# Performance work log

Hardware: AMD Instinct MI355X
Metric: run time of the kernel (lower is better)

## Reference

```python
"""One inference step (DEPTH layers) of a hybrid decoder: parallel gated branches of a causal
Conformer convolution module and chunkwise multi-scale retention (RetNet), merged by per-channel
sigmoid gates and one output projection, followed by a dense squared-ReLU MLP, all with sandwich
RMSNorm (pre- and post-norm around every sub-layer).

Inputs:
  x_prompt   (BATCH, SEQ, D_MODEL)          new sequences, positions 0..SEQ-1
  x_sample   (DEC_BATCH, DEC_SEQ, D_MODEL)  new tokens at positions PAST_LEN..PAST_LEN+DEC_SEQ-1
  cache_conv (DEPTH, DEC_BATCH, CONV_WIDTH-1, CONV_DIM)            last GLU-output rows of the conv branch
  state_ret  (DEPTH, DEC_BATCH, RET_HEADS, RET_QK_DIM, RET_V_DIM)  retention recurrent state
  weights (leading DEPTH axis).
Output tuple:
  y_prompt        (BATCH, SEQ, D_MODEL)
  y_sample        (DEC_BATCH, DEC_SEQ, D_MODEL)
  new_conv_prompt (DEPTH, BATCH, CONV_WIDTH-1, CONV_DIM)
  new_ret_prompt  (DEPTH, BATCH, RET_HEADS, RET_QK_DIM, RET_V_DIM)
  new_conv_sample (DEPTH, DEC_BATCH, CONV_WIDTH-1, CONV_DIM)
  new_ret_sample  (DEPTH, DEC_BATCH, RET_HEADS, RET_QK_DIM, RET_V_DIM)
"""
import jax, jax.numpy as jnp
from jax import lax
import numpy as np

D_MODEL = 1024
BATCH = 8
SEQ = 2048
DEPTH = 1
DEC_BATCH = 128
DEC_SEQ = 1
PAST_LEN = 16384

CONV_DIM = D_MODEL // 2
CONV_WIDTH = 31
RET_HEADS = 4
RET_QK_DIM = 128
RET_V_DIM = 256
RET_QK_WIDTH = RET_HEADS * RET_QK_DIM
RET_V_WIDTH = RET_HEADS * RET_V_DIM
RET_CHUNK = 128
FFN_DIM = 4 * D_MODEL
ROPE_BASE = 10000.0
EPS = 1e-6
IN_SIZES = (CONV_DIM, CONV_DIM, RET_QK_WIDTH, RET_QK_WIDTH, RET_V_WIDTH, RET_V_WIDTH, D_MODEL, D_MODEL)
IN_COLS = sum(IN_SIZES)
IN_SPLITS = [int(s) for s in np.cumsum(IN_SIZES)[:-1]]


def rms_norm(x, w):
    xf = x.astype(jnp.float32)
    y = xf * lax.rsqrt(jnp.mean(xf * xf, axis=-1, keepdims=True) + EPS)
    return (y * w.astype(jnp.float32)).astype(x.dtype)


def layer_norm(x, w, b):
    xf = x.astype(jnp.float32)
    mu = jnp.mean(xf, axis=-1, keepdims=True)
    xc = xf - mu
    y = xc * lax.rsqrt(jnp.mean(xc * xc, axis=-1, keepdims=True) + EPS)
    return (y * w.astype(jnp.float32) + b.astype(jnp.float32)).astype(x.dtype)


def rotary(x, pos):
    half = x.shape[-1] // 2
    freqs = 1.0 / (ROPE_BASE ** jnp.linspace(0.0, 1.0, half, dtype=jnp.float32))
    ang = pos[:, None] * freqs[None, :]
    c = jnp.cos(ang)[None, :, None, :]
    s = jnp.sin(ang)[None, :, None, :]
    x1, x2 = x[..., :half], x[..., half:]
    return jnp.concatenate([x1 * c - x2 * s, x2 * c + x1 * s], axis=-1)


def log_gammas():
    return jnp.log1p(-jnp.exp2(-5.0 - jnp.arange(RET_HEADS, dtype=jnp.float32)))


def retention_chunk(S, q, k, v):
    C = q.shape[1]
    lg = log_gammas()
    idx = jnp.arange(C, dtype=jnp.float32)
    diff = idx[:, None] - idx[None, :]
    causal = diff >= 0
    expo = jnp.where(causal, diff, 0.0)
    decay = jnp.where(causal[None], jnp.exp(expo[None] * lg[:, None, None]), 0.0)
    scores = jnp.einsum('bihd,bjhd->bhij', q, k) * decay[None]
    intra = jnp.einsum('bhij,bjhe->bihe', scores, v)
    q_decay = jnp.exp((idx + 1.0)[:, None] * lg[None, :])
    cross = jnp.einsum('bihd,bhde->bihe', q, S) * q_decay[None, :, :, None]
    k_decay = jnp.exp((C - 1.0 - idx)[:, None] * lg[None, :])
    S_new = jnp.exp(C * lg)[None, :, None, None] * S + jnp.einsum(
        'bjhd,bjhe->bhde', k * k_decay[None, :, :, None], v)
    return S_new, intra + cross


def retention_scan(q, k, v, S0):
    B, T = q.shape[0], q.shape[1]
    chunk = RET_CHUNK if T % RET_CHUNK == 0 else T
    n = T // chunk

    def to_chunks(a):
        return jnp.moveaxis(a.reshape(B, n, chunk, a.shape[2], a.shape[3]), 1, 0)

    def step(S, qkv):
        qc, kc, vc = qkv
        return retention_chunk(S, qc, kc, vc)

    S_fin, o = lax.scan(step, S0, (to_chunks(q), to_chunks(k), to_chunks(v)))
    o = jnp.moveaxis(o, 0, 1).reshape(B, T, RET_HEADS, RET_V_DIM)
    return S_fin, o


def mixer(xn, conv_buf, ret_state, pos, w_in, w_dw, b_dw, conv_ln_w, conv_ln_b,
          w_conv_out, w_ret_out, w_o):
    B, T, _ = xn.shape
    proj = xn @ w_in
    a_val, a_gate, q, k, v, g, gate_a, gate_b = jnp.split(proj, IN_SPLITS, axis=-1)

    u = a_val * jax.nn.sigmoid(a_gate)
    full = jnp.concatenate([conv_buf.astype(u.dtype), u], axis=1)
    conv = lax.conv_general_dilated(
        full, w_dw[:, None, :], window_strides=(1,), padding='VALID',
        dimension_numbers=('NWC', 'WIO', 'NWC'), feature_group_count=CONV_DIM) + b_dw
    new_buf = full[:, full.shape[1] - (CONV_WIDTH - 1):]
    a_out = jax.nn.silu(layer_norm(conv, conv_ln_w, conv_ln_b)) @ w_conv_out

    qf = rotary(q.reshape(B, T, RET_HEADS, RET_QK_DIM).astype(jnp.float32), pos)
    kf = rotary(k.reshape(B, T, RET_HEADS, RET_QK_DIM).astype(jnp.float32), pos) * (RET_QK_DIM ** -0.5)
    vf = v.reshape(B, T, RET_HEADS, RET_V_DIM).astype(jnp.float32)
    S_new, o = retention_scan(qf, kf, vf, ret_state.astype(jnp.float32))
    o = o * lax.rsqrt(jnp.mean(o * o, axis=-1, keepdims=True) + EPS)
    o = o.reshape(B, T, RET_V_WIDTH).astype(xn.dtype)
    b_out = (jax.nn.silu(g) * o) @ w_ret_out

    merged = jax.nn.sigmoid(gate_a) * a_out + jax.nn.sigmoid(gate_b) * b_out
    return merged @ w_o, new_buf, S_new


def block(x, conv_buf, ret_state, pos, p):
    (n_mix_pre, n_mix_post, w_in, w_dw, b_dw, conv_ln_w, conv_ln_b, w_conv_out,
     w_ret_out, w_o, n_ffn_pre, n_ffn_post, w_up, w_down) = p
    m, new_buf, S_new = mixer(rms_norm(x, n_mix_pre), conv_buf, ret_state, pos, w_in, w_dw, b_dw,
                              conv_ln_w, conv_ln_b, w_conv_out, w_ret_out, w_o)
    h = x + rms_norm(m, n_mix_post)
    f = jnp.square(jax.nn.relu(rms_norm(h, n_ffn_pre) @ w_up)) @ w_down
    return h + rms_norm(f, n_ffn_post), new_buf, S_new


def setup_inputs(seed: int = 0) -> dict:
    key = jax.random.key(seed)
    ks = jax.random.split(key, 20)
    f32 = jnp.float32

    def nrm(k, shape, scale):
        return jax.random.normal(k, shape, f32) * scale

    def gain(k, n):
        return 1.0 + nrm(k, (DEPTH, n), 0.02)

    return {
        "x_prompt": nrm(ks[0], (BATCH, SEQ, D_MODEL), 1.0),
        "x_sample": nrm(ks[1], (DEC_BATCH, DEC_SEQ, D_MODEL), 1.0),
        "cache_conv": nrm(ks[2], (DEPTH, DEC_BATCH, CONV_WIDTH - 1, CONV_DIM), 0.5),
        "state_ret": nrm(ks[3], (DEPTH, DEC_BATCH, RET_HEADS, RET_QK_DIM, RET_V_DIM), 0.5),
        "norm_mix_pre": gain(ks[4], D_MODEL),
        "norm_mix_post": gain(ks[5], D_MODEL),
        "w_in": nrm(ks[6], (DEPTH, D_MODEL, IN_COLS), D_MODEL ** -0.5),
        "w_dw": nrm(ks[7], (DEPTH, CONV_WIDTH, CONV_DIM), CONV_WIDTH ** -0.5),
        "b_dw": nrm(ks[8], (DEPTH, CONV_DIM), 0.01),
        "conv_ln_w": gain(ks[9], CONV_DIM),
        "conv_ln_b": nrm(ks[10], (DEPTH, CONV_DIM), 0.01),
        "w_conv_out": nrm(ks[11], (DEPTH, CONV_DIM, D_MODEL), CONV_DIM ** -0.5),
        "w_ret_out": nrm(ks[12], (DEPTH, RET_V_WIDTH, D_MODEL), RET_V_WIDTH ** -0.5),
        "w_o": nrm(ks[13], (DEPTH, D_MODEL, D_MODEL), D_MODEL ** -0.5),
        "norm_ffn_pre": gain(ks[14], D_MODEL),
        "norm_ffn_post": gain(ks[15], D_MODEL),
        "w_ffn_up": nrm(ks[16], (DEPTH, D_MODEL, FFN_DIM), D_MODEL ** -0.5),
        "w_ffn_down": nrm(ks[17], (DEPTH, FFN_DIM, D_MODEL), FFN_DIM ** -0.5),
    }


def reference(x_prompt, x_sample, cache_conv, state_ret, norm_mix_pre, norm_mix_post, w_in,
              w_dw, b_dw, conv_ln_w, conv_ln_b, w_conv_out, w_ret_out, w_o, norm_ffn_pre,
              norm_ffn_post, w_ffn_up, w_ffn_down):
    B, T = x_prompt.shape[0], x_prompt.shape[1]
    Bs, Ts = x_sample.shape[0], x_sample.shape[1]
    pos_p = jnp.arange(T, dtype=jnp.float32)
    pos_s = PAST_LEN + jnp.arange(Ts, dtype=jnp.float32)
    zero_buf = jnp.zeros((B, CONV_WIDTH - 1, CONV_DIM), x_prompt.dtype)
    zero_S = jnp.zeros((B, RET_HEADS, RET_QK_DIM, RET_V_DIM), jnp.float32)

    xp, xs = x_prompt, x_sample
    conv_p, ret_p, conv_s, ret_s = [], [], [], []
    for l in range(DEPTH):
        p = (norm_mix_pre[l], norm_mix_post[l], w_in[l], w_dw[l], b_dw[l], conv_ln_w[l],
             conv_ln_b[l], w_conv_out[l], w_ret_out[l], w_o[l], norm_ffn_pre[l],
             norm_ffn_post[l], w_ffn_up[l], w_ffn_down[l])
        xp, cb, sp = block(xp, zero_buf, zero_S, pos_p, p)
        xs, cbs, ss = block(xs, cache_conv[l], state_ret[l], pos_s, p)
        conv_p.append(cb)
        ret_p.append(sp)
        conv_s.append(cbs)
        ret_s.append(ss)

    new_conv_prompt = jnp.stack(conv_p)
    new_ret_prompt = jnp.stack(ret_p)
    new_conv_sample = jnp.stack(conv_s)
    new_ret_sample = jnp.stack(ret_s)
    return (xp, xs, new_conv_prompt, new_ret_prompt, new_conv_sample, new_ret_sample)
```

## Files before the change

kernel.hip:

```cpp
#include <hip/hip_runtime.h>
#include <hip/hip_cooperative_groups.h>
#include <cstdio>
#include <cstdint>
namespace cg = cooperative_groups;

#define LAS __attribute__((address_space(3)))
typedef unsigned short bf16_t;
typedef short bf16x8 __attribute__((ext_vector_type(8)));
typedef float f32x4 __attribute__((ext_vector_type(4)));
typedef unsigned u32x4 __attribute__((ext_vector_type(4)));
typedef unsigned u32x2 __attribute__((ext_vector_type(2)));

constexpr int DM = 1024, NB = 8, SEQ = 2048, MP = NB * SEQ  , MS = 128, RT = MP + MS  ;
constexpr int CD = 512, CW = 31, NH = 4, DK = 128, DV = 256, FF = 4096, NIN = 6144;
constexpr float EPS = 1e-6f;
constexpr size_t O_NCP = (size_t)RT * DM;
constexpr size_t O_NRP = O_NCP + (size_t)NB * 30 * CD;
constexpr size_t O_NCS = O_NRP + (size_t)NB * NH * DK * DV;
constexpr size_t O_NRS = O_NCS + (size_t)MS * 30 * CD;
constexpr size_t WS_CTL = 0, WS_BAR = 4096, WS_WIN = 131072, WS_WCO = WS_WIN + (size_t)NIN * DM * 2, WS_WRO = WS_WCO + (size_t)DM * CD * 2,
                 WS_WO = WS_WRO + (size_t)DM * DM * 2, WS_WUP = WS_WO + (size_t)DM * DM * 2, WS_WDN = WS_WUP + (size_t)FF * DM * 2,
                 WS_ACT = WS_WDN + (size_t)FF * DM * 2;
constexpr size_t A_U = 0, A_Q = A_U + (size_t)RT * 512 * 2, A_K = A_Q + (size_t)RT * 512 * 2, A_V = A_K + (size_t)RT * 512 * 2,
                 A_SG = A_V + (size_t)RT * 1024 * 2, A_SA = A_SG + (size_t)RT * 1024 * 2, A_SB = A_SA + (size_t)RT * 1024 * 2,
                 A_AACT = A_SB + (size_t)RT * 1024 * 2, A_END = A_AACT + (size_t)RT * 512 * 2;
constexpr size_t A_M2 = (size_t)RT * 1024 * 2  , A_HN = 0  , A_F = 0  , A_UP = (size_t)RT * 1024 * 4;
static_assert(A_UP + (size_t)RT * FF * 2 <= A_END, "act region");
constexpr size_t WS_SSQ = WS_ACT + A_END, WS_END = WS_SSQ + (size_t)MP * 16 * 4;
constexpr size_t WS_XCH = WS_END;
constexpr size_t WS_XCHS = WS_XCH + 3 * 64 * 256 * 4 * 4;
constexpr size_t WS_WCO2 = WS_XCHS + 3 * 8 * 16 * 32 * 4;
constexpr size_t WS_END2 = WS_WCO2 + (size_t)DM * DM * 2;
constexpr size_t AA_OFF = (size_t)RT * 1024;
constexpr size_t CTL_XCNT = 20480;
constexpr size_t CTL_XCNTS = CTL_XCNT + 3 * 64 * 256;
constexpr size_t CTL_ZERO = CTL_XCNTS + 3 * 8 * 256;
static_assert(CTL_ZERO <= WS_WIN, "control words");
constexpr int LDS_BYTES = 147456;

struct Ctx {
    const float *xp, *xs, *cache_conv, *state_ret, *n_mix_pre, *n_mix_post, *w_in, *w_dw, *b_dw, *ln_w, *ln_b, *w_co, *w_ro, *w_o,
        *n_ffn_pre, *n_ffn_post, *w_up, *w_dn;
    float* out; unsigned char* ws;
};

__device__ __forceinline__ unsigned pk2(float lo, float hi) { unsigned r; asm volatile("v_cvt_pk_bf16_f32 %0, %1, %2" : "=v"(r) : "v"(lo), "v"(hi)); return r; }
__device__ __forceinline__ float bflo(unsigned w) { return __uint_as_float(w << 16); }
__device__ __forceinline__ float bfhi(unsigned w) { return __uint_as_float(w & 0xffff0000u); }
__device__ __forceinline__ float bf2f(bf16_t b) { return __uint_as_float(((unsigned)b) << 16); }
__device__ __forceinline__ float sigm(float x) { return __builtin_amdgcn_rcpf(1.0f + __expf(-x)); }
__device__ __forceinline__ float wave_sum(float v) {
#pragma unroll
    for (int o = 1; o < 64; o <<= 1) v += __shfl_xor(v, o);
    return v;
}
#define LDS_WAIT() asm volatile("s_waitcnt lgkmcnt(0)" ::: "memory")
__device__ __forceinline__ int otid() { int t = threadIdx.x; asm volatile("" : "+v"(t)); return t; }
__device__ __forceinline__ const float* xrow(const Ctx& c, int row) { return row < MP ? c.xp + (size_t)row * DM : c.xs + (size_t)(row - MP) * DM; }

namespace pg8 {
constexpr int BM = 256, BK = 64, HALF = 128, HTB = HALF * BK * 2, STAGE_BYTES = 8 * HTB, NXCD = 8, WGM = 8;
__host__ __device__ __forceinline__ int lds_byte(int r, int c) { const int st = (r >> 4) * 2 + (c >> 5), rr = r & 15, cc = c & 31, ob = rr * 64 + cc * 2; return st * 1024 + (ob ^ (((ob >> 9) & 1) << 5)); }
__host__ __device__ __forceinline__ void stage_rc(int b, int& R, int& C) { const int st = b / 1024, sb = b % 1024, swz = sb ^ (((sb >> 9) & 1) << 5); R = (st >> 1) * 16 + swz / 64; C = (st & 1) * 32 + (swz % 64) / 2; }
__host__ __device__ __forceinline__ int perm32(int rho) { const int n = rho >> 4, i = rho & 15; return 8 * (i >> 2) + 4 * n + (i & 3); }
struct Unit { int pm, pn; int sel = 0; };
struct Gemm { const bf16_t* A; const bf16_t* Bt; int M, N, K; const float* ssq = nullptr; const bf16_t* A2 = nullptr; const bf16_t* Bt2 = nullptr; int nt0 = 0; };
struct StaticOrder {
    int nM, nN, nwg, G, c;
    __device__ void init(int M, int N, int G_, int c_) { nM = M / BM; nN = N / BM; nwg = nM * nN; G = G_; c = c_; }
    __device__ bool next(int i, Unit& u) const {
        const long L = (long)i * G + c; if (L >= nwg) return false;
        int wgid = (int)L; { const int q = nwg / NXCD, r = nwg % NXCD, xcd = wgid % NXCD, off = wgid / NXCD; wgid = (xcd < r ? xcd * (q + 1) : r * (q + 1) + (xcd - r) * q) + off; }
        const int nig = WGM * nN, gid = wgid / nig, fm = gid * WGM, gsz = (nM - fm) < WGM ? (nM - fm) : WGM;
        u.pm = fm + ((wgid % nig) % gsz); u.pn = (wgid % nig) / gsz; return true;
    }
};
template <class Epi, bool ALIGN_EPI = false, bool SP2 = true, bool HNORM = false, bool P3 = false>
__device__ __forceinline__ void gemm_phase(LAS unsigned char* lds, const Gemm g, const StaticOrder& S, const Epi& E) {
    int tid_ = threadIdx.x; asm volatile("" : "+v"(tid_));
    const int tid = tid_, wid = __builtin_amdgcn_readfirstlane(tid >> 6), lane = tid & 63, wr = wid >> 2, wc = wid & 3, fr = lane & 15, fq = lane >> 4;
    const int K = g.K, nt = K / BK;
    unsigned voffA[2], voffB[2];
#pragma unroll
    for (int i = 0; i < 2; ++i) { int R, C; stage_rc(tid * 16 + i * 8192, R, C); const int Rb = (R & ~31) + perm32(R & 31);
        voffA[i] = (unsigned)(R * K + C) * 2u; voffB[i] = (unsigned)(Rb * K + C) * 2u; }
    const size_t kstep = (size_t)(BK * 2);
    const size_t hstep = (size_t)HALF * K * 2;
    const size_t tstep = 2 * hstep;
    const unsigned ldsw = (unsigned)wid * 1024u;
    const int aoff = lds_byte(wr * 64 + fr, fq * 8), boff = lds_byte(wc * 32 + fr, fq * 8);
#define PG8_SA(b, h) (((b) * 2 + (h)) * HTB)
#define PG8_SB(b, h) ((4 + (b) * 2 + (h)) * HTB)
#define PG8_STAGE(bufoff, gbase, voff) do { _Pragma("unroll") for (int _i = 0; _i < 2; ++_i) \
        __builtin_amdgcn_global_load_lds((const unsigned*)((const char*)(gbase) + (voff)[_i]), (LAS unsigned*)(lds + (bufoff) + ldsw + _i * 8192), 16, 0, 0); } while (0)
#define PG8_LDA(dst, b, h) do { _Pragma("unroll") for (int m = 0; m < 4; ++m) _Pragma("unroll") for (int k = 0; k < 2; ++k) dst[m][k] = *(const LAS bf16x8*)(lds + PG8_SA(b, h) + aoff + m * 2048 + k * 1024); } while (0)
#define PG8_LDB(dst, b, h) do { _Pragma("unroll") for (int n = 0; n < 2; ++n) _Pragma("unroll") for (int k = 0; k < 2; ++k) dst[n][k] = *(const LAS bf16x8*)(lds + PG8_SB(b, h) + boff + n * 2048 + k * 1024); } while (0)
#define PG8_MMA(ai, bj, At, Bt) do { __builtin_amdgcn_s_setprio(1); _Pragma("unroll") for (int m = 0; m < 4; ++m) _Pragma("unroll") for (int n = 0; n < 2; ++n) _Pragma("unroll") for (int k = 0; k < 2; ++k) \
        acc[ai][bj][m][n] = __builtin_amdgcn_mfma_f32_16x16x32_bf16(Bt[n][k], At[m][k], acc[ai][bj][m][n], 0, 0, 0); __builtin_amdgcn_s_setprio(0); } while (0)
#define PG8_WAIT_V(n) asm volatile("s_waitcnt vmcnt(" #n ")" ::: "memory")
#define PG8_WAIT_L(n) asm volatile("s_waitcnt lgkmcnt(" #n ")" ::: "memory")
#define PG8_BAR __builtin_amdgcn_s_barrier()
#define PG8_SCHED __builtin_amdgcn_sched_barrier(0)
    Unit cur, nxt; int ui = 0;
    if (!S.next(0, cur)) return;
    f32x4 acc[2][2][4][2];
#pragma unroll
    for (int a = 0; a < 2; ++a)
#pragma unroll
        for (int b = 0; b < 2; ++b)
#pragma unroll
            for (int m = 0; m < 4; ++m)
#pragma unroll
                for (int n = 0; n < 2; ++n) acc[a][b][m][n] = (f32x4){0.f, 0.f, 0.f, 0.f};
    bf16x8 At[4][2], B0[2][2], B1[2][2];
    const char* cA = (const char*)g.A + (size_t)cur.pm * tstep; const char* cB = (const char*)g.Bt + (size_t)cur.pn * tstep;
    LAS float* hrt = (LAS float*)(lds + STAGE_BYTES);
    if constexpr (HNORM) {
        if (tid < 256) { const float* q = g.ssq + (size_t)(cur.pm * 256 + tid) * 16; float r[4];
#pragma unroll
            for (int hh = 0; hh < 4; ++hh) { const f32x4 v = *(const f32x4*)(q + 4 * hh); r[hh] = 1.0f / sqrtf(((v.x + v.y) + (v.z + v.w)) * (1.0f / 256.0f) + 1e-6f); }
            *(LAS f32x4*)(hrt + tid * 4) = (f32x4){r[0] / r[1], r[1] / r[2], r[2] / r[3], r[3]}; }
        asm volatile("s_waitcnt vmcnt(0) lgkmcnt(0)" ::: "memory"); PG8_BAR;
    }
    if constexpr (SP2) {
        PG8_STAGE(PG8_SB(0, 0), cB, voffB); PG8_STAGE(PG8_SB(0, 1), cB + hstep, voffB); PG8_STAGE(PG8_SA(0, 0), cA, voffA); PG8_STAGE(PG8_SA(0, 1), cA + hstep, voffA);
        if (wr == 1) PG8_BAR;
        PG8_WAIT_V(2); PG8_BAR;
        PG8_STAGE(PG8_SB(1, 0), cB + kstep, voffB); PG8_STAGE(PG8_SA(1, 0), cA + kstep, voffA); PG8_STAGE(PG8_SB(1, 1), cB + hstep + kstep, voffB);
        PG8_WAIT_V(6); PG8_BAR;
    } else {
    PG8_STAGE(PG8_SB(0, 0), cB, voffB); PG8_STAGE(PG8_SA(0, 0), cA, voffA); PG8_STAGE(PG8_SB(0, 1), cB + hstep, voffB); PG8_STAGE(PG8_SA(0, 1), cA + hstep, voffA);
    if (wr == 1) PG8_BAR;
    PG8_WAIT_V(4); PG8_BAR;
    PG8_STAGE(PG8_SB(1, 0), cB + kstep, voffB); PG8_STAGE(PG8_SA(1, 0), cA + kstep, voffA); PG8_STAGE(PG8_SB(1, 1), cB + hstep + kstep, voffB);
    PG8_WAIT_V(6); PG8_BAR;
    }
    for (;;) {
        bool has_next; const char* nA; const char* nB; int ntc = nt;
        if constexpr (P3) { has_next = (ui == 0); nxt = cur; nxt.sel = 1; ntc = (ui == 0) ? g.nt0 : nt;
            nA = has_next ? (const char*)g.A2 + (size_t)cur.pm * tstep : cA; nB = has_next ? (const char*)g.Bt2 + (size_t)cur.pn * tstep : cB; }
        else { has_next = S.next(ui + 1, nxt);
            nA = has_next ? (const char*)g.A + (size_t)nxt.pm * tstep : cA; nB = has_next ? (const char*)g.Bt + (size_t)nxt.pn * tstep : cB; }
        for (int t = 0; t < ntc; t += 2) {
            const bool last = (t == ntc - 2);
            const char* a1 = cA + (size_t)(t + 1) * kstep;
            const char* a2 = last ? nA : cA + (size_t)(t + 2) * kstep; const char* b2 = last ? nB : cB + (size_t)(t + 2) * kstep;
            const char* a3 = a2 + kstep; const char* b3 = b2 + kstep;
            if constexpr (HNORM) { if ((!P3 || ui == 1) && (t == 4 || t == 8 || t == 12)) { const int hi = (t >> 2) - 1;
#pragma unroll
                for (int ai = 0; ai < 2; ++ai)
#pragma unroll
                    for (int m = 0; m < 4; ++m) { const float f = hrt[(ai * 128 + wr * 64 + m * 16 + fr) * 4 + hi];
#pragma unroll
                        for (int bj = 0; bj < 2; ++bj)
#pragma unroll
                            for (int n = 0; n < 2; ++n) acc[ai][bj][m][n] *= f; } } }
            if constexpr (SP2) {
            PG8_LDB(B0, 0, 0); PG8_LDB(B1, 0, 1); PG8_SCHED; PG8_LDA(At, 0, 0); PG8_STAGE(PG8_SA(1, 1), a1 + hstep, voffA);
            PG8_WAIT_V(8); PG8_WAIT_L(0); PG8_BAR; PG8_MMA(0, 0, At, B0); PG8_MMA(0, 1, At, B1); PG8_BAR; PG8_SCHED;
            PG8_LDA(At, 0, 1); PG8_STAGE(PG8_SB(0, 0), b2, voffB); PG8_STAGE(PG8_SB(0, 1), b2 + hstep, voffB); PG8_STAGE(PG8_SA(0, 0), a2, voffA);
            PG8_WAIT_V(8); PG8_WAIT_L(0); PG8_BAR; PG8_MMA(1, 0, At, B0); PG8_MMA(1, 1, At, B1); PG8_BAR; PG8_SCHED;
            PG8_LDB(B0, 1, 0); PG8_LDB(B1, 1, 1); PG8_SCHED; PG8_LDA(At, 1, 0); PG8_STAGE(PG8_SA(0, 1), a2 + hstep, voffA);
            PG8_WAIT_V(8); PG8_WAIT_L(0); PG8_BAR; PG8_MMA(0, 0, At, B0); PG8_MMA(0, 1, At, B1); PG8_BAR; PG8_SCHED;
            PG8_LDA(At, 1, 1); PG8_STAGE(PG8_SB(1, 0), b3, voffB); PG8_STAGE(PG8_SB(1, 1), b3 + hstep, voffB); PG8_STAGE(PG8_SA(1, 0), a3, voffA);
            PG8_WAIT_V(8); PG8_WAIT_L(0); PG8_BAR; PG8_MMA(1, 0, At, B0); PG8_MMA(1, 1, At, B1); PG8_BAR; PG8_SCHED;
            } else {
            PG8_LDB(B0, 0, 0); PG8_SCHED; PG8_LDA(At, 0, 0); PG8_STAGE(PG8_SA(1, 1), a1 + hstep, voffA);
            PG8_WAIT_L(8); PG8_BAR; PG8_WAIT_L(0); PG8_MMA(0, 0, At, B0); PG8_BAR; PG8_SCHED;
            PG8_LDB(B1, 0, 1); PG8_STAGE(PG8_SB(0, 0), b2, voffB);
            PG8_BAR; PG8_WAIT_L(0); PG8_MMA(0, 1, At, B1); PG8_BAR;
            PG8_LDA(At, 0, 1); PG8_STAGE(PG8_SA(0, 0), a2, voffA);
            PG8_BAR; PG8_WAIT_L(0); PG8_MMA(1, 0, At, B0); PG8_BAR; PG8_SCHED;
            PG8_STAGE(PG8_SB(0, 1), b2 + hstep, voffB);
            PG8_WAIT_V(6); PG8_BAR; PG8_MMA(1, 1, At, B1); PG8_BAR;
            PG8_LDB(B0, 1, 0); PG8_SCHED; PG8_LDA(At, 1, 0); PG8_STAGE(PG8_SA(0, 1), a2 + hstep, voffA);
            PG8_WAIT_L(8); PG8_BAR; PG8_WAIT_L(0); PG8_MMA(0, 0, At, B0); PG8_BAR; PG8_SCHED;
            PG8_LDB(B1, 1, 1); PG8_STAGE(PG8_SB(1, 0), b3, voffB);
            PG8_BAR; PG8_WAIT_L(0); PG8_MMA(0, 1, At, B1); PG8_BAR;
            PG8_LDA(At, 1, 1); PG8_STAGE(PG8_SA(1, 0), a3, voffA);
            PG8_BAR; PG8_WAIT_L(0); PG8_MMA(1, 0, At, B0); PG8_BAR; PG8_SCHED;
            PG8_STAGE(PG8_SB(1, 1), b3 + hstep, voffB);
            PG8_WAIT_V(6); PG8_BAR; PG8_MMA(1, 1, At, B1); PG8_BAR;
            }
        }
        if constexpr (HNORM) { if (!P3 || ui == 1) {
#pragma unroll
            for (int ai = 0; ai < 2; ++ai)
#pragma unroll
                for (int m = 0; m < 4; ++m) { const float f = hrt[(ai * 128 + wr * 64 + m * 16 + fr) * 4 + 3];
#pragma unroll
                    for (int bj = 0; bj < 2; ++bj)
#pragma unroll
                        for (int n = 0; n < 2; ++n) acc[ai][bj][m][n] *= f; } } }
        if constexpr (ALIGN_EPI) { if (wr == 0) PG8_BAR; }
        if constexpr (!Epi::AFTER_DRAIN) E(acc, cur, wr, wc, fr, fq);
        if (!has_next) break;
#pragma unroll
        for (int a = 0; a < 2; ++a)
#pragma unroll
            for (int b = 0; b < 2; ++b)
#pragma unroll
                for (int m = 0; m < 4; ++m)
#pragma unroll
                    for (int n = 0; n < 2; ++n) acc[a][b][m][n] = (f32x4){0.f, 0.f, 0.f, 0.f};
        cur = nxt; cA = nA; cB = nB; ++ui;
        if constexpr (ALIGN_EPI) { if (wr == 1) PG8_BAR; }
    }
    PG8_WAIT_V(0);
    if constexpr (!ALIGN_EPI) { if (wr == 0) PG8_BAR; }
    PG8_BAR;
    if constexpr (Epi::AFTER_DRAIN) E.fused(acc, cur, wr, wc, fr, fq, lds, tid);
#undef PG8_SA
#undef PG8_SB
#undef PG8_STAGE
#undef PG8_LDA
#undef PG8_LDB
#undef PG8_MMA
#undef PG8_WAIT_V
#undef PG8_WAIT_L
#undef PG8_BAR
#undef PG8_SCHED
}
}

enum { EK_IN = 0, EK_CO, EK_RO, EK_WO, EK_UP, EK_DN };

template <int KIND>
__device__ __forceinline__ void epi8(const Ctx& c, int row, int col, f32x4 v0, f32x4 v1) {
    unsigned char* act = c.ws + WS_ACT;
    if constexpr (KIND == EK_IN) {
        if (col < 1024) {
            u32x2 w; w.x = pk2(v0[0] * sigm(v0[1]), v0[2] * sigm(v0[3])); w.y = pk2(v1[0] * sigm(v1[1]), v1[2] * sigm(v1[3]));
            *(u32x2*)((bf16_t*)(act + A_U) + (size_t)row * 512 + (col >> 1)) = w;
        } else if (col < 2048) {
            const bool isk = col >= 1536; const int cc = col - (isk ? 1536 : 1024), h = cc >> 7, i0 = (cc & 127) >> 1;
            const float pos = row < MP ? (float)(row & (SEQ - 1)) : 16384.0f;
            const float sc = isk ? 0.08838834764831845f : 1.0f;
            const float* freq = (const float*)(c.ws + WS_CTL + 256);
            const f32x4 fv = *(const f32x4*)(freq + i0);
            float x1[4] = {v0[0], v0[2], v1[0], v1[2]}, x2[4] = {v0[1], v0[3], v1[1], v1[3]}, o1[4], o2[4];
#pragma unroll
            for (int p = 0; p < 4; ++p) {
                const float ang = pos * fv[p];
                const double a = (double)ang; const double n = rint(a * 0.15915494309189535);
                const float r = (float)(a - n * 6.283185307179586);
                const float sn = __sinf(r) * sc, cs = __cosf(r) * sc;
                o1[p] = x1[p] * cs - x2[p] * sn; o2[p] = x2[p] * cs + x1[p] * sn;
            }
            bf16_t* dst = (bf16_t*)(act + (isk ? A_K : A_Q)) + (size_t)row * 512 + h * 128 + i0;
            u32x2 w1, w2; w1.x = pk2(o1[0], o1[1]); w1.y = pk2(o1[2], o1[3]); w2.x = pk2(o2[0], o2[1]); w2.y = pk2(o2[2], o2[3]);
            *(u32x2*)dst = w1; *(u32x2*)(dst + 64) = w2;
        } else {
            const int seg = (col - 2048) >> 10, cc = (col - 2048) & 1023;
            float f[8] = {v0[0], v0[1], v0[2], v0[3], v1[0], v1[1], v1[2], v1[3]};
            if (seg == 1) {
#pragma unroll
                for (int j = 0; j < 8; ++j) f[j] = f[j] * sigm(f[j]);
            } else if (seg >= 2) {
#pragma unroll
                for (int j = 0; j < 8; ++j) f[j] = sigm(f[j]);
            }
            u32x4 w; w.x = pk2(f[0], f[1]); w.y = pk2(f[2], f[3]); w.z = pk2(f[4], f[5]); w.w = pk2(f[6], f[7]);
            *(u32x4*)((bf16_t*)(act + A_V + (size_t)seg * ((size_t)RT * 1024 * 2)) + (size_t)row * 1024 + cc) = w;
        }
    } else if constexpr (KIND == EK_CO) {
        u32x4* p = (u32x4*)((bf16_t*)(act + A_SA) + (size_t)row * 1024 + col); const u32x4 g = *p;
        u32x4 w; w.x = pk2(v0[0] * bflo(g.x), v0[1] * bfhi(g.x)); w.y = pk2(v0[2] * bflo(g.y), v0[3] * bfhi(g.y));
        w.z = pk2(v1[0] * bflo(g.z), v1[1] * bfhi(g.z)); w.w = pk2(v1[2] * bflo(g.w), v1[3] * bfhi(g.w));
        *p = w;
    } else if constexpr (KIND == EK_RO) {
        const u32x4 t = *(const u32x4*)((bf16_t*)(act + A_SA) + (size_t)row * 1024 + col);
        u32x4* p = (u32x4*)((bf16_t*)(act + A_SB) + (size_t)row * 1024 + col); const u32x4 g = *p;
        u32x4 w; w.x = pk2(bflo(t.x) + v0[0] * bflo(g.x), bfhi(t.x) + v0[1] * bfhi(g.x)); w.y = pk2(bflo(t.y) + v0[2] * bflo(g.y), bfhi(t.y) + v0[3] * bfhi(g.y));
        w.z = pk2(bflo(t.z) + v1[0] * bflo(g.z), bfhi(t.z) + v1[1] * bfhi(g.z)); w.w = pk2(bflo(t.w) + v1[2] * bflo(g.w), bfhi(t.w) + v1[3] * bfhi(g.w));
        *p = w;
    } else if constexpr (KIND == EK_WO) {
        u32x4 w; w.x = pk2(v0[0], v0[1]); w.y = pk2(v0[2], v0[3]); w.z = pk2(v1[0], v1[1]); w.w = pk2(v1[2], v1[3]);
        *(u32x4*)((bf16_t*)(act + A_M2) + (size_t)row * DM + col) = w;
    } else if constexpr (KIND == EK_UP) {
        float f[8] = {v0[0], v0[1], v0[2], v0[3], v1[0], v1[1], v1[2], v1[3]};
#pragma unroll
        for (int j = 0; j < 8; ++j) { const float r = fmaxf(f[j], 0.f); f[j] = r * r; }
        u32x4 w; w.x = pk2(f[0], f[1]); w.y = pk2(f[2], f[3]); w.z = pk2(f[4], f[5]); w.w = pk2(f[6], f[7]);
        *(u32x4*)((bf16_t*)(act + A_UP) + (size_t)row * FF + col) = w;
    } else {
        u32x4 w; w.x = pk2(v0[0], v0[1]); w.y = pk2(v0[2], v0[3]); w.z = pk2(v1[0], v1[1]); w.w = pk2(v1[2], v1[3]);
        *(u32x4*)((bf16_t*)(act + A_F) + (size_t)row * DM + col) = w;
    }
}

template <int KIND> struct Epi {
    static constexpr bool AFTER_DRAIN = false;
    Ctx c;
    __device__ __forceinline__ void operator()(const f32x4 (&acc)[2][2][4][2], const pg8::Unit& u, int wr, int wc, int fr, int fq) const {
#pragma unroll
        for (int ai = 0; ai < 2; ++ai)
#pragma unroll
            for (int m = 0; m < 4; ++m) {
                const int row = u.pm * 256 + ai * 128 + wr * 64 + m * 16 + fr;
#pragma unroll
                for (int bj = 0; bj < 2; ++bj) epi8<KIND>(c, row, u.pn * 256 + bj * 128 + wc * 32 + 8 * fq, acc[ai][bj][m][0], acc[ai][bj][m][1]);
            }
    }
};

__device__ __forceinline__ void row_rms_exchange(const Ctx& c, int set, const f32x4 (&v)[2][2][4][2], const pg8::Unit& u, int wr, int wc, int fr, int fq, LAS unsigned char* lds, int tid) {
    LAS float* P = (LAS float*)lds;
    LAS float* S = (LAS float*)(lds + 8192);
    unsigned* slots = (unsigned*)(c.ws + WS_XCH) + (size_t)set * 64 * 256 * 4;
    unsigned* cnt = (unsigned*)(c.ws + WS_CTL + CTL_XCNT) + (size_t)(set * 64 + u.pm) * 64;
#pragma unroll
    for (int ai = 0; ai < 2; ++ai)
#pragma unroll
        for (int m = 0; m < 4; ++m) {
            float q = 0.f;
#pragma unroll
            for (int bj = 0; bj < 2; ++bj)
#pragma unroll
                for (int n = 0; n < 2; ++n) { const f32x4 x = v[ai][bj][m][n]; q += (x[0] * x[0] + x[1] * x[1]) + (x[2] * x[2] + x[3] * x[3]); }
            q += __shfl_xor(q, 16); q += __shfl_xor(q, 32);
            if (fq == 0) P[(ai * 128 + wr * 64 + m * 16 + fr) * 4 + wc] = q;
        }
    __syncthreads();
    if (tid < 256) {
        const float t = (P[tid * 4 + 0] + P[tid * 4 + 1]) + (P[tid * 4 + 2] + P[tid * 4 + 3]);
        __hip_atomic_store(slots + ((size_t)(u.pm * 256 + tid) * 4 + u.pn), __float_as_uint(t), __ATOMIC_RELAXED, __HIP_MEMORY_SCOPE_AGENT);
    }
    asm volatile("s_waitcnt vmcnt(0)" ::: "memory");
    __syncthreads();
    if (tid == 0) {
        __hip_atomic_fetch_add(cnt, 1u, __ATOMIC_RELAXED, __HIP_MEMORY_SCOPE_AGENT);
        unsigned sp = 0;
        while (__hip_atomic_load(cnt, __ATOMIC_RELAXED, __HIP_MEMORY_SCOPE_AGENT) < 4u) { __builtin_amdgcn_s_sleep(1); if (++sp > (1u << 22)) break; }
        __builtin_amdgcn_fence(__ATOMIC_ACQUIRE, "agent");
        asm volatile("s_waitcnt vmcnt(0)" ::: "memory");
    }
    __syncthreads();
    if (tid < 256) {
        const unsigned* sl = slots + (size_t)(u.pm * 256 + tid) * 4;
        float t = 0.f;
#pragma unroll
        for (int k = 0; k < 4; ++k) t += __uint_as_float(__hip_atomic_load(sl + k, __ATOMIC_RELAXED, __HIP_MEMORY_SCOPE_AGENT));
        S[tid] = 1.0f / sqrtf(t * (1.0f / DM) + EPS);
    }
    __syncthreads();
}
struct EpiWoFused {
    static constexpr bool AFTER_DRAIN = true;
    Ctx c;
    __device__ __forceinline__ void fused(f32x4 (&acc)[2][2][4][2], const pg8::Unit& u, int wr, int wc, int fr, int fq, LAS unsigned char* lds, int tid) const {
        row_rms_exchange(c, 1, acc, u, wr, wc, fr, fq, lds, tid);
        const LAS float* S = (const LAS float*)(lds + 8192);
        bf16_t* MB = (bf16_t*)(c.ws + WS_ACT + A_M2); bf16_t* HN = (bf16_t*)(c.ws + WS_ACT + A_HN);
#pragma unroll
        for (int bj = 0; bj < 2; ++bj) {
            const int col = u.pn * 256 + bj * 128 + wc * 32 + 8 * fq;
            const f32x4 g0 = *(const f32x4*)(c.n_mix_post + col), g1 = *(const f32x4*)(c.n_mix_post + col + 4);
#pragma unroll
            for (int ai = 0; ai < 2; ++ai)
#pragma unroll
                for (int m = 0; m < 4; ++m) { const int rl = ai * 128 + wr * 64 + m * 16 + fr; const float rs = S[rl]; const size_t ro = (size_t)(u.pm * 256 + rl) * DM + col;
                    const f32x4 x0 = __builtin_nontemporal_load((const f32x4*)(c.xp + ro)), x1 = __builtin_nontemporal_load((const f32x4*)(c.xp + ro + 4));
                    const f32x4 h0 = x0 + acc[ai][bj][m][0] * rs * g0, h1 = x1 + acc[ai][bj][m][1] * rs * g1;
                    acc[ai][bj][m][0] = h0; acc[ai][bj][m][1] = h1;
                    u32x4 w; w.x = pk2(h0[0], h0[1]); w.y = pk2(h0[2], h0[3]); w.z = pk2(h1[0], h1[1]); w.w = pk2(h1[2], h1[3]);
                    *(u32x4*)(MB + ro) = w; }
        }
        row_rms_exchange(c, 2, acc, u, wr, wc, fr, fq, lds, tid);
#pragma unroll
        for (int bj = 0; bj < 2; ++bj) {
            const int col = u.pn * 256 + bj * 128 + wc * 32 + 8 * fq;
            const f32x4 g0 = *(const f32x4*)(c.n_ffn_pre + col), g1 = *(const f32x4*)(c.n_ffn_pre + col + 4);
#pragma unroll
            for (int ai = 0; ai < 2; ++ai)
#pragma unroll
                for (int m = 0; m < 4; ++m) { const int rl = ai * 128 + wr * 64 + m * 16 + fr; const float rs = S[rl]; const size_t ro = (size_t)(u.pm * 256 + rl) * DM + col;
                    const f32x4 a = acc[ai][bj][m][0] * rs * g0, b = acc[ai][bj][m][1] * rs * g1;
                    u32x4 w; w.x = pk2(a[0], a[1]); w.y = pk2(a[2], a[3]); w.z = pk2(b[0], b[1]); w.w = pk2(b[2], b[3]);
                    *(u32x4*)(HN + ro) = w; }
        }
    }
};

__device__ __forceinline__ float small_rms_exchange(const Ctx& c, int set, int mt, int ng, int lane, const f32x4& s0, const f32x4& s1) {
    const int fr = lane & 15, fq = lane >> 4;
    unsigned* slots = (unsigned*)(c.ws + WS_XCHS) + (size_t)((set * 8 + mt) * 16) * 32;
    unsigned* cnt = (unsigned*)(c.ws + WS_CTL + CTL_XCNTS) + (size_t)(set * 8 + mt) * 64;
    float q = ((s0[0] * s0[0] + s0[1] * s0[1]) + (s0[2] * s0[2] + s0[3] * s0[3])) + ((s1[0] * s1[0] + s1[1] * s1[1]) + (s1[2] * s1[2] + s1[3] * s1[3]));
    q += __shfl_xor(q, 16); q += __shfl_xor(q, 32);
    if (fq == 0) __hip_atomic_store(slots + fr * 32 + ng, __float_as_uint(q), __ATOMIC_RELAXED, __HIP_MEMORY_SCOPE_AGENT);
    asm volatile("s_waitcnt vmcnt(0)" ::: "memory");
    if (lane == 0) {
        __hip_atomic_fetch_add(cnt, 1u, __ATOMIC_RELAXED, __HIP_MEMORY_SCOPE_AGENT);
        unsigned sp = 0;
        while (__hip_atomic_load(cnt, __ATOMIC_RELAXED, __HIP_MEMORY_SCOPE_AGENT) < 32u) { __builtin_amdgcn_s_sleep(1); if (++sp > (1u << 22)) break; }
    }
    __builtin_amdgcn_fence(__ATOMIC_ACQUIRE, "agent");
    asm volatile("s_waitcnt vmcnt(0)" ::: "memory");
    float t = 0.f;
#pragma unroll
    for (int k = 0; k < 8; ++k) t += __uint_as_float(__hip_atomic_load(slots + fr * 32 + fq * 8 + k, __ATOMIC_RELAXED, __HIP_MEMORY_SCOPE_AGENT));
    t += __shfl_xor(t, 16); t += __shfl_xor(t, 32);
    return 1.0f / sqrtf(t * (1.0f / DM) + EPS);
}
template <int KIND>
__device__ __forceinline__ void small_fused(const Ctx& c, int mt, int ng, int lane, f32x4 s0, f32x4 s1) {
    const int fr = lane & 15, fq = lane >> 4, col = ng * 32 + 8 * fq;
    const size_t ro = (size_t)(MP + mt * 16 + fr) * DM + col;
    bf16_t* MB = (bf16_t*)(c.ws + WS_ACT + A_M2);
    if constexpr (KIND == EK_WO) {
        const float rs = small_rms_exchange(c, 0, mt, ng, lane, s0, s1);
        const float* xr = c.xs + (size_t)(mt * 16 + fr) * DM + col;
        const f32x4 g0 = *(const f32x4*)(c.n_mix_post + col), g1 = *(const f32x4*)(c.n_mix_post + col + 4);
        const f32x4 h0 = *(const f32x4*)xr + s0 * rs * g0, h1 = *(const f32x4*)(xr + 4) + s1 * rs * g1;
        u32x4 w; w.x = pk2(h0[0], h0[1]); w.y = pk2(h0[2], h0[3]); w.z = pk2(h1[0], h1[1]); w.w = pk2(h1[2], h1[3]);
        *(u32x4*)(MB + ro) = w;
        const float rs2 = small_rms_exchange(c, 1, mt, ng, lane, h0, h1);
        const f32x4 p0 = *(const f32x4*)(c.n_ffn_pre + col), p1 = *(const f32x4*)(c.n_ffn_pre + col + 4);
        const f32x4 a = h0 * rs2 * p0, b = h1 * rs2 * p1;
        u32x4 v; v.x = pk2(a[0], a[1]); v.y = pk2(a[2], a[3]); v.z = pk2(b[0], b[1]); v.w = pk2(b[2], b[3]);
        *(u32x4*)((bf16_t*)(c.ws + WS_ACT + A_HN) + ro) = v;
    } else {
        const float rs = small_rms_exchange(c, 2, mt, ng, lane, s0, s1);
        const u32x4 hw = *(const u32x4*)(MB + ro);
        const f32x4 h0 = {bflo(hw.x), bfhi(hw.x), bflo(hw.y), bfhi(hw.y)}, h1 = {bflo(hw.z), bfhi(hw.z), bflo(hw.w), bfhi(hw.w)};
        const f32x4 g0 = *(const f32x4*)(c.n_ffn_post + col), g1 = *(const f32x4*)(c.n_ffn_post + col + 4);
        float* p = c.out + ro;
        *(f32x4*)p = h0 + s0 * rs * g0; *(f32x4*)(p + 4) = h1 + s1 * rs * g1;
    }
}

struct EpiDnFused {
    static constexpr bool AFTER_DRAIN = true;
    Ctx c;
    __device__ __forceinline__ void fused(const f32x4 (&acc)[2][2][4][2], const pg8::Unit& u, int wr, int wc, int fr, int fq, LAS unsigned char* lds, int tid) const {
        row_rms_exchange(c, 0, acc, u, wr, wc, fr, fq, lds, tid);
        const LAS float* S = (const LAS float*)(lds + 8192);
#pragma unroll
        for (int bj = 0; bj < 2; ++bj) {
            const int col = u.pn * 256 + bj * 128 + wc * 32 + 8 * fq;
            const f32x4 g0 = *(const f32x4*)(c.n_ffn_post + col), g1 = *(const f32x4*)(c.n_ffn_post + col + 4);
#pragma unroll
            for (int ai = 0; ai < 2; ++ai)
#pragma unroll
                for (int m = 0; m < 4; ++m) { const int rl = ai * 128 + wr * 64 + m * 16 + fr; const float rs = S[rl];
                    float* p = c.out + (size_t)(u.pm * 256 + rl) * DM + col;
                    const u32x4 hw = __builtin_nontemporal_load((const u32x4*)((const bf16_t*)(c.ws + WS_ACT + A_M2) + (size_t)(u.pm * 256 + rl) * DM + col));
                    const f32x4 h0 = {bflo(hw.x), bfhi(hw.x), bflo(hw.y), bfhi(hw.y)}, h1 = {bflo(hw.z), bfhi(hw.z), bflo(hw.w), bfhi(hw.w)};
                    __builtin_nontemporal_store(h0 + acc[ai][bj][m][0] * rs * g0, (f32x4*)p); __builtin_nontemporal_store(h1 + acc[ai][bj][m][1] * rs * g1, (f32x4*)(p + 4)); }
        }
    }
};

struct EpiP3 {
    static constexpr bool AFTER_DRAIN = false;
    Ctx c;
    __device__ __forceinline__ void operator()(const f32x4 (&acc)[2][2][4][2], const pg8::Unit& u, int wr, int wc, int fr, int fq) const {
        if (u.sel == 0) { Epi<EK_CO> e{c}; e(acc, u, wr, wc, fr, fq); } else { Epi<EK_RO> e{c}; e(acc, u, wr, wc, fr, fq); }
    }
};

template <int KIND, int N, int K, int NI, class BigEpi = Epi<KIND>, bool ALIGN = false, bool HNORM = false, bool DO_BIG = true, bool DO_SMALL = true, int LDA = K, int LDB = K, bool P3 = false>
__device__ __forceinline__ void gemm_all(const Ctx& c, LAS unsigned char* lds, const bf16_t* A, const bf16_t* Bt, const bf16_t* A2 = nullptr, const bf16_t* Bt2 = nullptr) {
    {
    if constexpr (DO_BIG) {
    pg8::StaticOrder S; S.init(MP, N, gridDim.x, blockIdx.x);
    BigEpi E{c};
    pg8::Gemm g{A, Bt, MP, N, K, (const float*)(c.ws + WS_SSQ), A2, Bt2, CD / 64};
    pg8::gemm_phase<BigEpi, ALIGN, true, HNORM, P3>(lds, g, S, E);
    __syncthreads();
    }
    if constexpr (DO_SMALL) {
    const int tid = otid(), wid = __builtin_amdgcn_readfirstlane(tid >> 6), lane = tid & 63, fr = lane & 15, fq = lane >> 4;
    LAS f32x4* red = (LAS f32x4*)lds;
    constexpr int nitems = 8 * (N / 32), kw = K / 8, KS = kw / 32, KB = KS > 4 ? 4 : KS;
    const unsigned toff = (unsigned)((fr * LDA + wid * kw + 8 * fq) * 2);
    const unsigned tb0 = (unsigned)((pg8::perm32(fr) * LDB + wid * kw + 8 * fq) * 2), tb1 = (unsigned)((pg8::perm32(16 + fr) * LDB + wid * kw + 8 * fq) * 2);
    for (int base = blockIdx.x * NI; base < nitems; base += gridDim.x * NI) {
        f32x4 a0[NI], a1[NI];
#pragma unroll
        for (int q = 0; q < NI; ++q) { a0[q] = (f32x4){0.f, 0.f, 0.f, 0.f}; a1[q] = (f32x4){0.f, 0.f, 0.f, 0.f}; }
#pragma unroll 1
        for (int k0 = 0; k0 < KS; k0 += KB) {
            bf16x8 af[NI][KB], b0[NI][KB], b1[NI][KB];
#pragma unroll
            for (int q = 0; q < NI; ++q) { const int item = base + q, mt = item & 7, ng = item >> 3;
                const char* ap = (const char*)(A + (size_t)(MP + mt * 16) * LDA) + (size_t)k0 * 64; const char* bp = (const char*)(Bt + (size_t)(ng * 32) * LDB) + (size_t)k0 * 64;
#pragma unroll
                for (int ks = 0; ks < KB; ++ks) { af[q][ks] = *(const bf16x8*)(ap + ks * 64 + toff); b0[q][ks] = *(const bf16x8*)(bp + ks * 64 + tb0); b1[q][ks] = *(const bf16x8*)(bp + ks * 64 + tb1); } }
#pragma unroll
            for (int q = 0; q < NI; ++q)
#pragma unroll
                for (int ks = 0; ks < KB; ++ks) { a0[q] = __builtin_amdgcn_mfma_f32_16x16x32_bf16(b0[q][ks], af[q][ks], a0[q], 0, 0, 0); a1[q] = __builtin_amdgcn_mfma_f32_16x16x32_bf16(b1[q][ks], af[q][ks], a1[q], 0, 0, 0); }
        }
#pragma unroll
        for (int q = 0; q < NI; ++q) { red[((q * 8 + wid) * 2 + 0) * 64 + lane] = a0[q]; red[((q * 8 + wid) * 2 + 1) * 64 + lane] = a1[q]; }
        __syncthreads();
        if (wid < NI && base + wid < nitems) {
            f32x4 s0 = red[((wid * 8) * 2 + 0) * 64 + lane], s1 = red[((wid * 8) * 2 + 1) * 64 + lane];
#pragma unroll
            for (int w = 1; w < 8; ++w) { s0 += red[((wid * 8 + w) * 2 + 0) * 64 + lane]; s1 += red[((wid * 8 + w) * 2 + 1) * 64 + lane]; }
            const int item = base + wid, mt = item & 7, ng = item >> 3;
            if constexpr (KIND == EK_WO || KIND == EK_DN) small_fused<KIND>(c, mt, ng, lane, s0, s1);
            else epi8<KIND>(c, MP + mt * 16 + fr, ng * 32 + 8 * fq, s0, s1);
        }
        __syncthreads();
    }
    }
    }
}

__device__ __forceinline__ int map_in(int n) {
    if (n < 512) return 2 * n;
    if (n < 1024) return 2 * (n - 512) + 1;
    if (n < 2048) { const int base = n < 1536 ? 1024 : 1536, cc = n - base, h = cc >> 7, d = cc & 127; return base + h * 128 + 2 * (d & 63) + (d >> 6); }
    return n;
}
struct WItem { const float* W; bf16_t* WT; int K, N, r; bool mapin; int ld; };
__device__ __forceinline__ void wt_load(const WItem& w, int lane, f32x4 (&v)[8]) {
    const int nblk = w.N / 32, kb = w.r / nblk, nb = w.r % nblk, k0 = 64 * kb, n0 = 32 * nb, kr = lane >> 3, seg = lane & 7;
    const float* wp = w.W + (size_t)(k0 + kr) * w.N + n0 + seg * 4;
#pragma unroll
    for (int i = 0; i < 8; ++i) v[i] = __builtin_nontemporal_load((const f32x4*)(wp + (size_t)(8 * i) * w.N));
}
__device__ __forceinline__ void wt_finish(const WItem& w, int lane, const f32x4 (&v)[8], LAS float* scr) {
    const int nblk = w.N / 32, kb = w.r / nblk, nb = w.r % nblk, k0 = 64 * kb, n0 = 32 * nb, kr = lane >> 3, seg = lane & 7;
#pragma unroll
    for (int i = 0; i < 8; ++i) { LAS float* d = scr + (8 * i + kr) * 33 + seg * 4; d[0] = v[i][0]; d[1] = v[i][1]; d[2] = v[i][2]; d[3] = v[i][3]; }
    LDS_WAIT();
    const int ch = lane & 7;
#pragma unroll
    for (int j = 0; j < 4; ++j) { const int n = (lane >> 3) + 8 * j; const LAS float* s = scr + (8 * ch) * 33 + n;
        u32x4 o; o.x = pk2(s[0 * 33], s[1 * 33]); o.y = pk2(s[2 * 33], s[3 * 33]); o.z = pk2(s[4 * 33], s[5 * 33]); o.w = pk2(s[6 * 33], s[7 * 33]);
        const int dn = w.mapin ? map_in(n0 + n) : (n0 + n);
        *(u32x4*)(w.WT + (size_t)dn * w.ld + k0 + 8 * ch) = o; }
    LDS_WAIT();
}
constexpr int WI_IN = (DM / 64) * (NIN / 32);
constexpr int WI_CO = (CD / 64) * (DM / 32), WI_RO = (DM / 64) * (DM / 32), WI_O = WI_RO, WI_UP = (DM / 64) * (FF / 32), WI_DN = (FF / 64) * (DM / 32);
constexpr int WI_TOTAL = WI_IN + WI_CO + WI_RO + WI_O + WI_UP + WI_DN;

__device__ __forceinline__ void wt_pair(const Ctx& c, int p, int lane, LAS float* scr) {
    int r = 2 * p; WItem w;
    if (r < WI_IN) { w.W = c.w_in; w.WT = (bf16_t*)(c.ws + WS_WIN); w.K = DM; w.N = NIN; w.mapin = true; w.ld = DM; }
    else if ((r -= WI_IN) < WI_CO) { w.W = c.w_co; w.WT = (bf16_t*)(c.ws + WS_WCO2); w.K = CD; w.N = DM; w.mapin = false; w.ld = DM; }
    else if ((r -= WI_CO) < WI_RO) { w.W = c.w_ro; w.WT = (bf16_t*)(c.ws + WS_WRO); w.K = DM; w.N = DM; w.mapin = false; w.ld = DM; }
    else if ((r -= WI_RO) < WI_O) { w.W = c.w_o; w.WT = (bf16_t*)(c.ws + WS_WO); w.K = DM; w.N = DM; w.mapin = false; w.ld = DM; }
    else if ((r -= WI_O) < WI_UP) { w.W = c.w_up; w.WT = (bf16_t*)(c.ws + WS_WUP); w.K = DM; w.N = FF; w.mapin = false; w.ld = DM; }
    else { r -= WI_UP; w.W = c.w_dn; w.WT = (bf16_t*)(c.ws + WS_WDN); w.K = FF; w.N = DM; w.mapin = false; w.ld = FF; }
    WItem w1 = w; w.r = r; w1.r = r + 1;
    f32x4 va[8], vb[8];
    wt_load(w, lane, va); wt_load(w1, lane, vb);
    wt_finish(w, lane, va, scr); wt_finish(w1, lane, vb, scr);
}
__device__ __forceinline__ void rms_rows4_to_bf16(const Ctx& c, int row0, int stride, const float* w, bf16_t* XN, int lane) {
    f32x4 v[4][4];
#pragma unroll
    for (int r = 0; r < 4; ++r) { const int row = row0 + r * stride;
        if (row < RT) { const float* x = xrow(c, row);
#pragma unroll
            for (int j = 0; j < 4; ++j) v[r][j] = __builtin_nontemporal_load((const f32x4*)x + 64 * j + lane); } }
#pragma unroll
    for (int r = 0; r < 4; ++r) { const int row = row0 + r * stride;
        if (row < RT) { float s = 0.f;
#pragma unroll
            for (int j = 0; j < 4; ++j) s += (v[r][j].x * v[r][j].x + v[r][j].y * v[r][j].y) + (v[r][j].z * v[r][j].z + v[r][j].w * v[r][j].w);
            const float rs = 1.0f / sqrtf(wave_sum(s) * (1.0f / DM) + EPS);
#pragma unroll
            for (int j = 0; j < 4; ++j) { const f32x4 g = *((const f32x4*)w + 64 * j + lane);
                u32x2 p; p.x = pk2(v[r][j].x * rs * g.x, v[r][j].y * rs * g.y); p.y = pk2(v[r][j].z * rs * g.z, v[r][j].w * rs * g.w);
                *((u32x2*)(XN + (size_t)row * DM) + 64 * j + lane) = p; } } }
}
__device__ __forceinline__ void phase0(const Ctx& c, LAS unsigned char* lds) {
    const int tid = otid(), wid = __builtin_amdgcn_readfirstlane(tid >> 6), lane = tid & 63;
    if (blockIdx.x == 0 && tid < 64) {
        const float xi = (float)tid / 63.0f;
        const float p = (float)exp((double)xi * 9.210340371976184);
        ((float*)(c.ws + WS_CTL + 256))[tid] = 1.0f / p;
    }
    LAS float* scr = (LAS float*)(lds + wid * 16384);
    const int gw = blockIdx.x * 8 + wid, NGW = gridDim.x * 8;
    bf16_t* XN = (bf16_t*)c.out;
    for (int row = gw; row < RT; row += 4 * NGW) rms_rows4_to_bf16(c, row, NGW, c.n_mix_pre, XN, lane);
    for (int p = gw; p < WI_IN / 2; p += NGW) wt_pair(c, p, lane, scr);
}

__device__ __forceinline__ void ret_prompt_item(const Ctx& c, LAS unsigned char* lds, int item) {
    const int tid = otid(), wid = __builtin_amdgcn_readfirstlane(tid >> 6), lane = tid & 63, fr = lane & 15, fq = lane >> 4;
    const int s = item & 3, h = (item >> 2) & 3, b = item >> 4;
    const float l2g = log2f(1.0f - exp2f(-5.0f - (float)h));
    unsigned char* act = c.ws + WS_ACT;
    const bf16_t* Q = (const bf16_t*)(act + A_Q); const bf16_t* Kg = (const bf16_t*)(act + A_K); const bf16_t* V = (const bf16_t*)(act + A_V); bf16_t* OB = (bf16_t*)c.out;
    float* SSQ = (float*)(c.ws + WS_SSQ);
    constexpr int LD = 136;
    LAS bf16_t* sQ = (LAS bf16_t*)lds; LAS bf16_t* sK = sQ + 128 * LD; LAS bf16_t* sKT = sK + 128 * LD; LAS bf16_t* sVT = sKT + 128 * LD; LAS bf16_t* sST = sVT + 64 * LD;
    for (int i = tid; i < 64 * LD / 2; i += 512) ((LAS unsigned*)sST)[i] = 0u;
    f32x4 Sacc[4];
#pragma unroll
    for (int e = 0; e < 4; ++e) Sacc[e] = (f32x4){0.f, 0.f, 0.f, 0.f};
    const float gC = exp2f(128.0f * l2g);
    const int il = 16 * wid + fr;
    u32x4 rq[4], rk[4]; unsigned kv[16], vv[8]; u32x2 sgv[4], sgc[4];
    const bf16_t* SGp = (const bf16_t*)(act + A_SG);
    const int dp = tid & 63, ep = tid & 31, jgv = tid >> 5;
    const int jgk = wid;
    const unsigned toq = (unsigned)(((tid >> 4) * 512 + (tid & 15) * 8) * 2);
    const unsigned tok = (unsigned)(2 * dp * 2);
    const unsigned tov = (unsigned)(((jgv * 8) * 1024 + 2 * ep) * 2);
    const unsigned tosg = (unsigned)((il * 1024 + 4 * fq) * 2);
#define RET_LOAD(CH) do { const size_t r0_ = (size_t)b * SEQ + (size_t)(CH) * 128; \
        const char* qb_ = (const char*)(Q + r0_ * 512 + h * 128); const char* kb_ = (const char*)(Kg + r0_ * 512 + h * 128); \
        const char* kt_ = (const char*)(Kg + (r0_ + jgk * 16) * 512 + h * 128); const char* vb_ = (const char*)(V + r0_ * 1024 + h * 256 + s * 64); \
        _Pragma("unroll") for (int i = 0; i < 4; ++i) { rq[i] = *(const u32x4*)(qb_ + (size_t)i * 32768 + toq); rk[i] = *(const u32x4*)(kb_ + (size_t)i * 32768 + toq); } \
        _Pragma("unroll") for (int jj = 0; jj < 16; ++jj) kv[jj] = *(const unsigned*)(kt_ + (size_t)jj * 1024 + tok); \
        _Pragma("unroll") for (int jj = 0; jj < 8; ++jj) vv[jj] = *(const unsigned*)(vb_ + (size_t)jj * 2048 + tov); \
        const char* sg_ = (const char*)(SGp + r0_ * 1024 + h * 256 + s * 64); \
        _Pragma("unroll") for (int et = 0; et < 4; ++et) sgv[et] = *(const u32x2*)(sg_ + (size_t)et * 32 + tosg); } while (0)
    RET_LOAD(0);
    for (int ch = 0; ch < SEQ / 128; ++ch) {
        const size_t r0 = (size_t)b * SEQ + (size_t)ch * 128;
#pragma unroll
        for (int i = 0; i < 4; ++i) { const int id = tid + 512 * i, row = id >> 4, cq = id & 15;
            *(LAS u32x4*)(sQ + row * LD + cq * 8) = rq[i]; *(LAS u32x4*)(sK + row * LD + cq * 8) = rk[i]; }
        {
            unsigned lo[8], hi[8];
#pragma unroll
            for (int jj = 0; jj < 16; jj += 2) {
                const float d0 = exp2f((float)(127 - (jgk * 16 + jj)) * l2g), d1 = exp2f((float)(127 - (jgk * 16 + jj + 1)) * l2g);
                lo[jj >> 1] = pk2(bflo(kv[jj]) * d0, bflo(kv[jj + 1]) * d1); hi[jj >> 1] = pk2(bfhi(kv[jj]) * d0, bfhi(kv[jj + 1]) * d1);
            }
            LAS u32x4* p0 = (LAS u32x4*)(sKT + (2 * dp) * LD + jgk * 16); LAS u32x4* p1 = (LAS u32x4*)(sKT + (2 * dp + 1) * LD + jgk * 16);
            p0[0] = (u32x4){lo[0], lo[1], lo[2], lo[3]}; p0[1] = (u32x4){lo[4], lo[5], lo[6], lo[7]};
            p1[0] = (u32x4){hi[0], hi[1], hi[2], hi[3]}; p1[1] = (u32x4){hi[4], hi[5], hi[6], hi[7]};
        }
        {
            u32x4 lo, hi;
            lo.x = (vv[0] & 0xffffu) | (vv[1] << 16); lo.y = (vv[2] & 0xffffu) | (vv[3] << 16); lo.z = (vv[4] & 0xffffu) | (vv[5] << 16); lo.w = (vv[6] & 0xffffu) | (vv[7] << 16);
            hi.x = (vv[0] >> 16) | (vv[1] & 0xffff0000u); hi.y = (vv[2] >> 16) | (vv[3] & 0xffff0000u); hi.z = (vv[4] >> 16) | (vv[5] & 0xffff0000u); hi.w = (vv[6] >> 16) | (vv[7] & 0xffff0000u);
            *(LAS u32x4*)(sVT + (2 * ep) * LD + jgv * 8) = lo; *(LAS u32x4*)(sVT + (2 * ep + 1) * LD + jgv * 8) = hi;
        }
#pragma unroll
        for (int et = 0; et < 4; ++et) sgc[et] = sgv[et];
        if (ch + 1 < SEQ / 128) RET_LOAD(ch + 1);
        __syncthreads();
        bf16x8 qf[4];
#pragma unroll
        for (int ks = 0; ks < 4; ++ks) qf[ks] = *(const LAS bf16x8*)(sQ + il * LD + ks * 32 + fq * 8);
        f32x4 sc[8];
#pragma unroll
        for (int jp = 0; jp < 8; jp += 2) {
            bf16x8 kf[2][4];
#pragma unroll
            for (int t = 0; t < 2; ++t)
#pragma unroll
                for (int ks = 0; ks < 4; ++ks) kf[t][ks] = *(const LAS bf16x8*)(sK + ((jp + t) * 16 + fr) * LD + ks * 32 + fq * 8);
#pragma unroll
            for (int t = 0; t < 2; ++t) { sc[jp + t] = (f32x4){0.f, 0.f, 0.f, 0.f};
#pragma unroll
                for (int ks = 0; ks < 4; ++ks) sc[jp + t] = __builtin_amdgcn_mfma_f32_16x16x32_bf16(kf[t][ks], qf[ks], sc[jp + t], 0, 0, 0); }
        }
        __syncthreads();
#pragma unroll
        for (int jt = 0; jt < 8; ++jt) { float pv[4];
#pragma unroll
            for (int jj = 0; jj < 4; ++jj) { const int df = il - (jt * 16 + 4 * fq + jj); pv[jj] = df >= 0 ? sc[jt][jj] * exp2f((float)df * l2g) : 0.f; }
            u32x2 w; w.x = pk2(pv[0], pv[1]); w.y = pk2(pv[2], pv[3]);
            *(LAS u32x2*)(sK + il * LD + jt * 16 + 4 * fq) = w; }
        LDS_WAIT(); __builtin_amdgcn_wave_barrier();
        f32x4 o[4];
#pragma unroll
        for (int ep2 = 0; ep2 < 4; ep2 += 2) {
            bf16x8 sf[2][4];
#pragma unroll
            for (int t = 0; t < 2; ++t)
#pragma unroll
                for (int ks = 0; ks < 4; ++ks) sf[t][ks] = *(const LAS bf16x8*)(sST + ((ep2 + t) * 16 + fr) * LD + ks * 32 + fq * 8);
#pragma unroll
            for (int t = 0; t < 2; ++t) { o[ep2 + t] = (f32x4){0.f, 0.f, 0.f, 0.f};
#pragma unroll
                for (int ks = 0; ks < 4; ++ks) o[ep2 + t] = __builtin_amdgcn_mfma_f32_16x16x32_bf16(sf[t][ks], qf[ks], o[ep2 + t], 0, 0, 0); }
        }
        const float qd = exp2f((float)(il + 1) * l2g);
#pragma unroll
        for (int et = 0; et < 4; ++et) { o[et] *= qd; Sacc[et] *= gC; }
#pragma unroll
        for (int k2 = 0; k2 < 4; k2 += 2) {
            bf16x8 pf[2], kf[2], vf[2][4];
#pragma unroll
            for (int t = 0; t < 2; ++t) { const int ks = k2 + t;
                pf[t] = *(const LAS bf16x8*)(sK + il * LD + ks * 32 + fq * 8); kf[t] = *(const LAS bf16x8*)(sKT + il * LD + ks * 32 + fq * 8);
#pragma unroll
                for (int et = 0; et < 4; ++et) vf[t][et] = *(const LAS bf16x8*)(sVT + (et * 16 + fr) * LD + ks * 32 + fq * 8); }
#pragma unroll
            for (int t = 0; t < 2; ++t)
#pragma unroll
                for (int et = 0; et < 4; ++et) { o[et] = __builtin_amdgcn_mfma_f32_16x16x32_bf16(vf[t][et], pf[t], o[et], 0, 0, 0);
                    Sacc[et] = __builtin_amdgcn_mfma_f32_16x16x32_bf16(kf[t], vf[t][et], Sacc[et], 0, 0, 0); }
        }
        float ss = 0.f;
#pragma unroll
        for (int et = 0; et < 4; ++et) { ss += (o[et][0] * o[et][0] + o[et][1] * o[et][1]) + (o[et][2] * o[et][2] + o[et][3] * o[et][3]);
            u32x2 w; w.x = pk2(o[et][0] * bflo(sgc[et].x), o[et][1] * bfhi(sgc[et].x)); w.y = pk2(o[et][2] * bflo(sgc[et].y), o[et][3] * bfhi(sgc[et].y));
            *(u32x2*)(OB + (r0 + il) * 1024 + h * 256 + s * 64 + et * 16 + 4 * fq) = w; }
        ss += __shfl_xor(ss, 16); ss += __shfl_xor(ss, 32);
        if (fq == 0) SSQ[(r0 + il) * 16 + h * 4 + s] = ss;
        __syncthreads();
#pragma unroll
        for (int et = 0; et < 4; ++et) { u32x2 w; w.x = pk2(Sacc[et][0], Sacc[et][1]); w.y = pk2(Sacc[et][2], Sacc[et][3]);
            *(LAS u32x2*)(sST + (et * 16 + fr) * LD + 16 * wid + 4 * fq) = w; }
    }
    float* nrp = c.out + O_NRP + ((size_t)(b * NH + h) * DK) * DV + s * 64;
#pragma unroll
    for (int et = 0; et < 4; ++et)
#pragma unroll
        for (int jj = 0; jj < 4; ++jj) nrp[(size_t)(16 * wid + 4 * fq + jj) * DV + et * 16 + fr] = Sacc[et][jj];
    __syncthreads();
#undef RET_LOAD
}

__device__ __forceinline__ float block_sum(float v, LAS float* red, int tid) {
    v = wave_sum(v);
    __syncthreads();
    if ((tid & 63) == 0) red[tid >> 6] = v;
    __syncthreads();
    float t = 0.f;
#pragma unroll
    for (int w = 0; w < 8; ++w) t += red[w];
    return t;
}

__device__ __forceinline__ void ret_sample_item(const Ctx& c, LAS unsigned char* lds, int item) {
    const int tid = otid(), b = item >> 2, h = item & 3, row = MP + b;
    unsigned char* act = c.ws + WS_ACT;
    const bf16_t* Q = (const bf16_t*)(act + A_Q) + (size_t)row * 512 + h * 128; const bf16_t* Kg = (const bf16_t*)(act + A_K) + (size_t)row * 512 + h * 128;
    const bf16_t* V = (const bf16_t*)(act + A_V) + (size_t)row * 1024 + h * 256; bf16_t* OB = (bf16_t*)c.out + (size_t)row * 1024 + h * 256;
    LAS float* sq = (LAS float*)lds; LAS float* sk = sq + 128; LAS float* red = sk + 128; LAS float* part = red + 16;
    if (tid < 128) sq[tid] = bf2f(Q[tid]); else if (tid < 256) sk[tid - 128] = bf2f(Kg[tid - 128]);
    __syncthreads();
    const float g = 1.0f - exp2f(-5.0f - (float)h);
    const int e4 = (tid & 63) * 4, dg = tid >> 6;
    const u32x2 vw = *(const u32x2*)(V + e4);
    const f32x4 vv = {bflo(vw.x), bfhi(vw.x), bflo(vw.y), bfhi(vw.y)};
    const float* Sin = c.state_ret + ((size_t)(b * NH + h) * DK + dg * 16) * DV + e4;
    float* Sout = c.out + O_NRS + ((size_t)(b * NH + h) * DK + dg * 16) * DV + e4;
    f32x4 oa = {0.f, 0.f, 0.f, 0.f};
    f32x4 sv[16];
#pragma unroll
    for (int dd = 0; dd < 16; ++dd) sv[dd] = __builtin_nontemporal_load((const f32x4*)(Sin + (size_t)dd * DV));
#pragma unroll
    for (int dd = 0; dd < 16; ++dd) { const float kd = sk[dg * 16 + dd], qd = sq[dg * 16 + dd];
        const f32x4 sn = sv[dd] * g + vv * kd; __builtin_nontemporal_store(sn, (f32x4*)(Sout + (size_t)dd * DV)); oa += sn * qd; }
    *(LAS f32x4*)(part + dg * 256 + e4) = oa;
    __syncthreads();
    float ov = 0.f;
    if (tid < 256) {
#pragma unroll
        for (int w = 0; w < 8; ++w) ov += part[w * 256 + tid];
    }
    const float tot = block_sum(ov * ov, red, tid);
    const float rs = 1.0f / sqrtf(tot * (1.0f / DV) + EPS);
    if (tid < 256) OB[tid] = (bf16_t)(pk2(bf2f(((const bf16_t*)(act + A_SG))[(size_t)row * 1024 + h * 256 + tid]) * ov * rs, 0.f) & 0xffffu);
    __syncthreads();
}

__device__ __forceinline__ void conv_prompt_item(const Ctx& c, LAS unsigned char* lds, int item) {
    const int tid = otid(), wid = tid >> 6, lane = tid & 63, b = item >> 6, t0 = (item & 63) * 32;
    unsigned char* act = c.ws + WS_ACT;
    const bf16_t* U = (const bf16_t*)(act + A_U) + (size_t)b * SEQ * 512; bf16_t* AA = (bf16_t*)c.out + AA_OFF + (size_t)b * SEQ * 1024;
    LAS bf16_t* sU = (LAS bf16_t*)lds; LAS float* sC = (LAS float*)(lds + 63488);
    {
        u32x4 uv[8];
#pragma unroll
        for (int i = 0; i < 8; ++i) { const int id = tid + 512 * i, lr = id >> 6, cq = id & 63, t = t0 - 30 + lr;
            uv[i] = (u32x4){0u, 0u, 0u, 0u}; if (t >= 0 && lr < 62) uv[i] = __builtin_nontemporal_load((const u32x4*)(U + (size_t)t * 512 + cq * 8)); }
#pragma unroll
        for (int i = 0; i < 8; ++i) { const int id = tid + 512 * i, lr = id >> 6, cq = id & 63;
            if (lr < 62) *(LAS u32x4*)(sU + lr * 512 + cq * 8) = uv[i]; }
    }
    float wreg[CW];
#pragma unroll
    for (int w = 0; w < CW; ++w) wreg[w] = c.w_dw[w * CD + tid];
    const float bias = c.b_dw[tid];
    __syncthreads();
#pragma unroll 1
    for (int tb = 0; tb < 4; ++tb) {
        float a[8];
#pragma unroll
        for (int o = 0; o < 8; ++o) a[o] = bias;
#pragma unroll
        for (int k = 0; k < 38; ++k) { const float u = bf2f(sU[(tb * 8 + k) * 512 + tid]);
#pragma unroll
            for (int o = 0; o < 8; ++o) { const int w = k - o; if (w >= 0 && w < CW) a[o] += u * wreg[w]; } }
#pragma unroll
        for (int o = 0; o < 8; ++o) sC[(tb * 8 + o) * 512 + tid] = a[o];
    }
    __syncthreads();
    const f32x4 g0 = *(const f32x4*)(c.ln_w + lane * 4), g1 = *(const f32x4*)(c.ln_w + 256 + lane * 4), b0 = *(const f32x4*)(c.ln_b + lane * 4), b1 = *(const f32x4*)(c.ln_b + 256 + lane * 4);
    for (int rr = wid; rr < 32; rr += 8) {
        f32x4 x0 = *(const LAS f32x4*)(sC + rr * 512 + lane * 4), x1 = *(const LAS f32x4*)(sC + rr * 512 + 256 + lane * 4);
        const float mean = wave_sum((x0.x + x0.y) + (x0.z + x0.w) + (x1.x + x1.y) + (x1.z + x1.w)) * (1.0f / CD);
        x0 -= mean; x1 -= mean;
        const float var = wave_sum((x0.x * x0.x + x0.y * x0.y) + (x0.z * x0.z + x0.w * x0.w) + (x1.x * x1.x + x1.y * x1.y) + (x1.z * x1.z + x1.w * x1.w)) * (1.0f / CD);
        const float rstd = 1.0f / sqrtf(var + EPS);
        f32x4 y0 = x0 * rstd * g0 + b0, y1 = x1 * rstd * g1 + b1;
#pragma unroll
        for (int j = 0; j < 4; ++j) { y0[j] = y0[j] * sigm(y0[j]); y1[j] = y1[j] * sigm(y1[j]); }
        u32x2 w0, w1; w0.x = pk2(y0.x, y0.y); w0.y = pk2(y0.z, y0.w); w1.x = pk2(y1.x, y1.y); w1.y = pk2(y1.z, y1.w);
        bf16_t* dst = AA + (size_t)(t0 + rr) * 1024;
        *(u32x2*)(dst + lane * 4) = w0; *(u32x2*)(dst + 256 + lane * 4) = w1;
    }
    if (t0 == SEQ - 32) {
        float* ncp = c.out + O_NCP + (size_t)b * 30 * CD;
        for (int id = tid; id < 30 * CD; id += 512) ncp[id] = bf2f(sU[(32 + (id >> 9)) * 512 + (id & 511)]);
    }
    __syncthreads();
}

__device__ __forceinline__ void conv_sample_item(const Ctx& c, LAS unsigned char* lds, int b) {
    const int tid = otid();
    unsigned char* act = c.ws + WS_ACT;
    LAS float* red = (LAS float*)lds;
    const float* cache = c.cache_conv + (size_t)b * 30 * CD; float* ncs = c.out + O_NCS + (size_t)b * 30 * CD;
    float acc = c.b_dw[tid];
#pragma unroll 1
    for (int w0 = 0; w0 < 30; w0 += 10) {
        float cv[10], wv[10];
#pragma unroll
        for (int w = 0; w < 10; ++w) { cv[w] = __builtin_nontemporal_load(cache + (w0 + w) * CD + tid); wv[w] = c.w_dw[(w0 + w) * CD + tid]; }
#pragma unroll
        for (int w = 0; w < 10; ++w) { acc += cv[w] * wv[w]; if (w0 + w >= 1) __builtin_nontemporal_store(cv[w], ncs + (w0 + w - 1) * CD + tid); }
    }
    const float u = bf2f(((const bf16_t*)(act + A_U))[(size_t)(MP + b) * 512 + tid]);
    acc += u * c.w_dw[30 * CD + tid]; ncs[29 * CD + tid] = u;
    const float mean = block_sum(acc, red, tid) * (1.0f / CD);
    const float d = acc - mean;
    const float var = block_sum(d * d, red, tid) * (1.0f / CD);
    float y = d * (1.0f / sqrtf(var + EPS)) * c.ln_w[tid] + c.ln_b[tid];
    y = y * sigm(y);
    ((bf16_t*)c.out + AA_OFF)[(size_t)(MP + b) * 1024 + tid] = (bf16_t)(pk2(y, 0.f) & 0xffffu);
    __syncthreads();
}

__device__ __forceinline__ void phase2(const Ctx& c, LAS unsigned char* lds, int rep) {
    for (int it = blockIdx.x; it < NB * NH * 4; it += gridDim.x) { const int x = it & 7, j = it >> 3; ret_prompt_item(c, lds, (x * 4 + (j >> 2)) * 4 + (j & 3)); }
    unsigned* counter = (unsigned*)(c.ws + WS_CTL) + rep;
    LAS int* sItem = (LAS int*)(lds + LDS_BYTES - 16);
    constexpr int N_CONV = MP / 32, N_RS = MS * NH, N_CS = MS, N_WQ = (WI_TOTAL - WI_IN) / 16, NTOT = N_CONV + N_RS + N_CS + N_WQ;
    static_assert((WI_TOTAL - WI_IN) % 16 == 0, "weight queue items");
    unsigned nxt = 0u;
    if (threadIdx.x == 0) nxt = atomicAdd(counter, 1u);
    for (;;) {
        if (threadIdx.x == 0) { *sItem = (int)nxt; nxt = atomicAdd(counter, 1u); }
        __syncthreads();
        const int it = __builtin_amdgcn_readfirstlane(*sItem);
        __syncthreads();
        if (it >= NTOT) break;
        if (it < N_CS) conv_sample_item(c, lds, it);
        else if (it < N_CS + N_CONV) conv_prompt_item(c, lds, it - N_CS);
        else if (it < N_CS + N_CONV + N_RS) ret_sample_item(c, lds, it - N_CS - N_CONV);
        else { const int t_ = otid(); const int wv = __builtin_amdgcn_readfirstlane(t_ >> 6);
            wt_pair(c, WI_IN / 2 + (it - N_CS - N_CONV - N_RS) * 8 + wv, t_ & 63, (LAS float*)(lds + wv * 16384)); __syncthreads(); }
    }
}

__device__ __forceinline__ void phase2b(const Ctx& c) {
    const int t_ = otid(); const int lane = t_ & 63, gw = blockIdx.x * 8 + (t_ >> 6), NGW = gridDim.x * 8;
    unsigned char* act = c.ws + WS_ACT;
    const float* SSQ = (const float*)(c.ws + WS_SSQ);
    for (int row0 = gw; row0 < RT; row0 += 4 * NGW) {
        u32x4 a[4][2], o[4][2]; float rs[4];
#pragma unroll
        for (int r = 0; r < 4; ++r) { const int row = row0 + r * NGW; rs[r] = 1.0f;
            if (row < RT) {
                const u32x4* sg = (const u32x4*)((bf16_t*)(act + A_SG) + (size_t)row * 1024 + lane * 16);
                const u32x4* ov = (const u32x4*)((const bf16_t*)c.out + (size_t)row * 1024 + lane * 16);
#pragma unroll
                for (int j = 0; j < 2; ++j) { a[r][j] = __builtin_nontemporal_load(sg + j); o[r][j] = __builtin_nontemporal_load(ov + j); }
                if (row < MP) { const f32x4 q = *(const f32x4*)(SSQ + (size_t)row * 16 + (lane >> 4) * 4); rs[r] = 1.0f / sqrtf(((q.x + q.y) + (q.z + q.w)) * (1.0f / DV) + EPS); }
            } }
#pragma unroll
        for (int r = 0; r < 4; ++r) { const int row = row0 + r * NGW;
            if (row < RT) { u32x4* dg = (u32x4*)((bf16_t*)(act + A_SG) + (size_t)row * 1024 + lane * 16); const float k = rs[r];
#pragma unroll
                for (int j = 0; j < 2; ++j) { const u32x4 x = a[r][j], y = o[r][j]; u32x4 w;
                    w.x = pk2(bflo(x.x) * bflo(y.x) * k, bfhi(x.x) * bfhi(y.x) * k); w.y = pk2(bflo(x.y) * bflo(y.y) * k, bfhi(x.y) * bfhi(y.y) * k);
                    w.z = pk2(bflo(x.z) * bflo(y.z) * k, bfhi(x.z) * bfhi(y.z) * k); w.w = pk2(bflo(x.w) * bflo(y.w) * k, bfhi(x.w) * bfhi(y.w) * k);
                    dg[j] = w; } } }
    }
}


#define XB_TMO      128
#define XB_XCNT(j)  (256  + 64 * (j))
#define XB_XSUB(j)  (1280 + 64 * (j))
#define XB_XGEN(j)  (2304 + 64 * (j))
#define XB_TOP      3328
#define XB_TOPGEN   3392
#define XCD_BAR_WORDS 3456
#define XB_SPIN_CAP (1u << 22)
__device__ __forceinline__ unsigned xb_ld(unsigned* p)              { return __hip_atomic_load(p, __ATOMIC_RELAXED, __HIP_MEMORY_SCOPE_AGENT); }
__device__ __forceinline__ unsigned xb_add(unsigned* p, unsigned v) { return __hip_atomic_fetch_add(p, v, __ATOMIC_RELAXED, __HIP_MEMORY_SCOPE_AGENT); }
__device__ __forceinline__ unsigned xb_xcc_id() { return (unsigned)__builtin_amdgcn_s_getreg((3 << 11) | 20) & 0xFu; }
#define XB_SPIN(cond, bar) do { unsigned _sp = 0; while (cond) { __builtin_amdgcn_s_sleep(1); \
    if ((++_sp & 255u) == 0u) { if (xb_ld(&(bar)[XB_TMO])) break; if (_sp > XB_SPIN_CAP) { atomicAdd(&(bar)[XB_TMO], 1u); break; } } } } while (0)
struct XcdBarrier { unsigned* bar; unsigned x; volatile LAS unsigned* st; };
__device__ __forceinline__ XcdBarrier xcd_barrier_post(unsigned* bar, volatile LAS unsigned* st) {
    XcdBarrier b; b.bar = bar; b.x = xb_xcc_id(); b.st = st;
    if (threadIdx.x == 0) (void)xb_add(&bar[XB_XCNT(b.x)], 1u);
    return b;
}
__device__ __forceinline__ void xcd_barrier_complete(unsigned* bar, unsigned x, unsigned& nloc, unsigned& nx) {
    const unsigned G = gridDim.x * gridDim.y * gridDim.z;
    unsigned sum, cnt, mine, sp = 0u;
    for (;;) {
        sum = 0u; cnt = 0u; mine = 0u;
#pragma unroll
        for (unsigned j = 0; j < 16; ++j) { const unsigned c = xb_ld(&bar[XB_XCNT(j)]); sum += c; cnt += (c > 0u) ? 1u : 0u; mine = (j == x) ? c : mine; }
        if (sum == G) break;
        __builtin_amdgcn_s_sleep(1);
        if ((++sp & 255u) == 0u) { if (xb_ld(&bar[XB_TMO])) break; if (sp > XB_SPIN_CAP) { atomicAdd(&bar[XB_TMO], 1u); break; } }
    }
    nloc = mine > 0u ? mine : 1u; nx = cnt > 0u ? cnt : 1u;
}
__device__ __forceinline__ void xcd_barrier(const XcdBarrier& b) {
    asm volatile("s_waitcnt vmcnt(0)" ::: "memory");
    __syncthreads();
    if (threadIdx.x == 0) {
        unsigned* bar = b.bar;
        __builtin_amdgcn_s_waitcnt(0);
        unsigned nloc = b.st[0], nx = b.st[1];
        if (nloc == 0u) { xcd_barrier_complete(bar, b.x, nloc, nx); b.st[0] = nloc; b.st[1] = nx; }
        const unsigned old = xb_add(&bar[XB_XSUB(b.x)], 1u);
        const unsigned gen = old / nloc;
        if (old + 1u == (gen + 1u) * nloc) {
            __builtin_amdgcn_fence(__ATOMIC_RELEASE, "agent");
            asm volatile("s_waitcnt vmcnt(0)" ::: "memory");
            const unsigned og = xb_add(&bar[XB_TOP], 1u);
            const unsigned tg = og / nx;
            if (og + 1u == (tg + 1u) * nx) xb_add(&bar[XB_TOPGEN], 1u);
            else XB_SPIN(xb_ld(&bar[XB_TOPGEN]) == tg, bar);
            __builtin_amdgcn_fence(__ATOMIC_ACQUIRE, "agent");
            xb_add(&bar[XB_XGEN(b.x)], 1u);
            asm volatile("s_waitcnt vmcnt(0)" ::: "memory");
        } else {
            XB_SPIN(xb_ld(&bar[XB_XGEN(b.x)]) == gen, bar);
            __builtin_amdgcn_fence(__ATOMIC_ACQUIRE, "agent");
            asm volatile("s_waitcnt vmcnt(0)" ::: "memory");
        }
    }
    __syncthreads();
}

__global__ void __launch_bounds__(512) fwd_megakernel(Ctx c) {
    extern __shared__ __attribute__((aligned(16))) unsigned char smem[];
    LAS unsigned char* lds = (LAS unsigned char*)smem;
    cg::grid_group grid = cg::this_grid();
    unsigned char* act = c.ws + WS_ACT;
    volatile LAS unsigned* xst = (volatile LAS unsigned*)(lds + LDS_BYTES - 32);
    if (threadIdx.x == 0) { xst[0] = 0u; xst[1] = 0u; }
    __syncthreads();
    const XcdBarrier xb = xcd_barrier_post((unsigned*)(c.ws + WS_BAR), xst);
    phase0(c, lds);
    if (c.ws == nullptr) grid.sync();
    xcd_barrier(xb);
    gemm_all<EK_IN, NIN, DM, 3, Epi<EK_IN>, true>(c, lds, (const bf16_t*)c.out, (const bf16_t*)(c.ws + WS_WIN));
    xcd_barrier(xb);
    phase2(c, lds, 0);
    xcd_barrier(xb);
    {
        const bf16_t* AAC = (const bf16_t*)c.out + AA_OFF; const bf16_t* WCO = (const bf16_t*)(c.ws + WS_WCO2);
        const bf16_t* OG = (const bf16_t*)c.out; const bf16_t* WRO = (const bf16_t*)(c.ws + WS_WRO);
        gemm_all<EK_RO, DM, DM, 1, EpiP3, true, true, true, false, DM, DM, true>(c, lds, AAC, WCO, OG, WRO);
        gemm_all<EK_CO, DM, CD, 1, Epi<EK_CO>, false, false, false, true, DM, DM>(c, lds, AAC, WCO);
        gemm_all<EK_RO, DM, DM, 1, Epi<EK_RO>, false, false, false, true>(c, lds, OG, WRO);
    }
    xcd_barrier(xb);
    gemm_all<EK_WO, DM, DM, 1, EpiWoFused>(c, lds, (const bf16_t*)(act + A_SB), (const bf16_t*)(c.ws + WS_WO));
    xcd_barrier(xb);
    gemm_all<EK_UP, FF, DM, 4, Epi<EK_UP>, true>(c, lds, (const bf16_t*)(act + A_HN), (const bf16_t*)(c.ws + WS_WUP));
    xcd_barrier(xb);
    gemm_all<EK_DN, DM, FF, 1, EpiDnFused>(c, lds, (const bf16_t*)(act + A_UP), (const bf16_t*)(c.ws + WS_WDN));
}

extern "C" void kernel_launch(void* const* d_in, const int* in_sizes, int n_in, void* d_out, int out_size, void* d_ws, size_t ws_size, hipStream_t stream) {
    static int grid_blocks = 0;
    if (!grid_blocks) {
        if (n_in != 18 || ws_size < WS_END2) { fprintf(stderr, "kernel_launch: unexpected n_in %d / ws_size %zu (need %zu)\n", n_in, ws_size, (size_t)WS_END2); grid_blocks = -1; return; }
        int dev = 0, cus = 0, per_cu = 0;
        hipGetDevice(&dev);
        hipDeviceGetAttribute(&cus, hipDeviceAttributeMultiprocessorCount, dev);
        if (hipFuncSetAttribute((const void*)fwd_megakernel, hipFuncAttributeMaxDynamicSharedMemorySize, LDS_BYTES) != hipSuccess) fprintf(stderr, "kernel_launch: hipFuncSetAttribute failed\n");
        hipOccupancyMaxActiveBlocksPerMultiprocessor(&per_cu, (const void*)fwd_megakernel, 512, LDS_BYTES);
        (void)hipGetLastError();
        if (per_cu < 1) { fprintf(stderr, "kernel_launch: occupancy query says %d blocks per CU\n", per_cu); per_cu = 1; }
        grid_blocks = cus * per_cu; if (grid_blocks > 256) grid_blocks = 256;
    }
    if (grid_blocks < 0) return;
    (void)hipMemsetAsync((char*)d_ws + WS_CTL, 0, CTL_ZERO, stream);
    Ctx c{};
    const float** f = (const float**)&c;
    for (int i = 0; i < 18; ++i) f[i] = (const float*)d_in[i];
    c.out = (float*)d_out; c.ws = (unsigned char*)d_ws;
    void* args[] = {&c};
    hipError_t e = hipLaunchCooperativeKernel((const void*)fwd_megakernel, dim3(grid_blocks), dim3(512), args, LDS_BYTES, stream);
    if (e != hipSuccess) fprintf(stderr, "cooperative launch failed: %s (grid %d)\n", hipGetErrorString(e), grid_blocks);
}
```

Before: 765.0 us.

## Split fused conv/retention output GEMM into two passes and store gates as u8

Removes the P3 path that ran the conv-output and retention-output GEMMs as one accumulation chain over a shared tile, and goes back to two separate GEMM passes with their own epilogues writing to a separate A_SB buffer. Sigmoid gate values are now quantized to 8-bit unsigned and stored in place of bf16, which halves gate memory traffic in the epilogues. The cost is a second pass over the output tile and reduced gate precision (1/255 steps), which may break numerical tolerance.

Result: no change. 761.3 us (-0.5%).

```diff
diff --git a/kernel.hip b/kernel.hip
--- a/kernel.hip
+++ b/kernel.hip
@@ -29,9 +29,7 @@
 constexpr size_t WS_SSQ = WS_ACT + A_END, WS_END = WS_SSQ + (size_t)MP * 16 * 4;
 constexpr size_t WS_XCH = WS_END;
 constexpr size_t WS_XCHS = WS_XCH + 3 * 64 * 256 * 4 * 4;
-constexpr size_t WS_WCO2 = WS_XCHS + 3 * 8 * 16 * 32 * 4;
-constexpr size_t WS_END2 = WS_WCO2 + (size_t)DM * DM * 2;
-constexpr size_t AA_OFF = (size_t)RT * 1024;
+constexpr size_t WS_END2 = WS_XCHS + 3 * 8 * 16 * 32 * 4;
 constexpr size_t CTL_XCNT = 20480;
 constexpr size_t CTL_XCNTS = CTL_XCNT + 3 * 64 * 256;
 constexpr size_t CTL_ZERO = CTL_XCNTS + 3 * 8 * 256;
@@ -48,6 +46,10 @@
 __device__ __forceinline__ float bflo(unsigned w) { return __uint_as_float(w << 16); }
 __device__ __forceinline__ float bfhi(unsigned w) { return __uint_as_float(w & 0xffff0000u); }
 __device__ __forceinline__ float bf2f(bf16_t b) { return __uint_as_float(((unsigned)b) << 16); }
+__device__ __forceinline__ unsigned pack_u8x4(float a, float b, float c, float d) {
+    return (unsigned)(a * 255.0f + 0.5f) | ((unsigned)(b * 255.0f + 0.5f) << 8) | ((unsigned)(c * 255.0f + 0.5f) << 16) | ((unsigned)(d * 255.0f + 0.5f) << 24);
+}
+__device__ __forceinline__ float u8f(unsigned w, int k) { return (float)((w >> (8 * k)) & 0xffu) * (1.0f / 255.0f); }
 __device__ __forceinline__ float sigm(float x) { return __builtin_amdgcn_rcpf(1.0f + __expf(-x)); }
 __device__ __forceinline__ float wave_sum(float v) {
 #pragma unroll
@@ -63,8 +65,8 @@
 __host__ __device__ __forceinline__ int lds_byte(int r, int c) { const int st = (r >> 4) * 2 + (c >> 5), rr = r & 15, cc = c & 31, ob = rr * 64 + cc * 2; return st * 1024 + (ob ^ (((ob >> 9) & 1) << 5)); }
 __host__ __device__ __forceinline__ void stage_rc(int b, int& R, int& C) { const int st = b / 1024, sb = b % 1024, swz = sb ^ (((sb >> 9) & 1) << 5); R = (st >> 1) * 16 + swz / 64; C = (st & 1) * 32 + (swz % 64) / 2; }
 __host__ __device__ __forceinline__ int perm32(int rho) { const int n = rho >> 4, i = rho & 15; return 8 * (i >> 2) + 4 * n + (i & 3); }
-struct Unit { int pm, pn; int sel = 0; };
-struct Gemm { const bf16_t* A; const bf16_t* Bt; int M, N, K; const float* ssq = nullptr; const bf16_t* A2 = nullptr; const bf16_t* Bt2 = nullptr; int nt0 = 0; };
+struct Unit { int pm, pn; };
+struct Gemm { const bf16_t* A; const bf16_t* Bt; int M, N, K; const float* ssq = nullptr; };
 struct StaticOrder {
     int nM, nN, nwg, G, c;
     __device__ void init(int M, int N, int G_, int c_) { nM = M / BM; nN = N / BM; nwg = nM * nN; G = G_; c = c_; }
@@ -75,7 +77,7 @@
         u.pm = fm + ((wgid % nig) % gsz); u.pn = (wgid % nig) / gsz; return true;
     }
 };
-template <class Epi, bool ALIGN_EPI = false, bool SP2 = true, bool HNORM = false, bool P3 = false>
+template <class Epi, bool ALIGN_EPI = false, bool SP2 = true, bool HNORM = false>
 __device__ __forceinline__ void gemm_phase(LAS unsigned char* lds, const Gemm g, const StaticOrder& S, const Epi& E) {
     int tid_ = threadIdx.x; asm volatile("" : "+v"(tid_));
     const int tid = tid_, wid = __builtin_amdgcn_readfirstlane(tid >> 6), lane = tid & 63, wr = wid >> 2, wc = wid & 3, fr = lane & 15, fq = lane >> 4;
@@ -136,17 +138,14 @@
     PG8_WAIT_V(6); PG8_BAR;
     }
     for (;;) {
-        bool has_next; const char* nA; const char* nB; int ntc = nt;
-        if constexpr (P3) { has_next = (ui == 0); nxt = cur; nxt.sel = 1; ntc = (ui == 0) ? g.nt0 : nt;
-            nA = has_next ? (const char*)g.A2 + (size_t)cur.pm * tstep : cA; nB = has_next ? (const char*)g.Bt2 + (size_t)cur.pn * tstep : cB; }
-        else { has_next = S.next(ui + 1, nxt);
-            nA = has_next ? (const char*)g.A + (size_t)nxt.pm * tstep : cA; nB = has_next ? (const char*)g.Bt + (size_t)nxt.pn * tstep : cB; }
-        for (int t = 0; t < ntc; t += 2) {
-            const bool last = (t == ntc - 2);
+        const bool has_next = S.next(ui + 1, nxt);
+        const char* nA = has_next ? (const char*)g.A + (size_t)nxt.pm * tstep : cA; const char* nB = has_next ? (const char*)g.Bt + (size_t)nxt.pn * tstep : cB;
+        for (int t = 0; t < nt; t += 2) {
+            const bool last = (t == nt - 2);
             const char* a1 = cA + (size_t)(t + 1) * kstep;
             const char* a2 = last ? nA : cA + (size_t)(t + 2) * kstep; const char* b2 = last ? nB : cB + (size_t)(t + 2) * kstep;
             const char* a3 = a2 + kstep; const char* b3 = b2 + kstep;
-            if constexpr (HNORM) { if ((!P3 || ui == 1) && (t == 4 || t == 8 || t == 12)) { const int hi = (t >> 2) - 1;
+            if constexpr (HNORM) { if (t == 4 || t == 8 || t == 12) { const int hi = (t >> 2) - 1;
 #pragma unroll
                 for (int ai = 0; ai < 2; ++ai)
 #pragma unroll
@@ -183,7 +182,7 @@
             PG8_WAIT_V(6); PG8_BAR; PG8_MMA(1, 1, At, B1); PG8_BAR;
             }
         }
-        if constexpr (HNORM) { if (!P3 || ui == 1) {
+        if constexpr (HNORM) {
 #pragma unroll
             for (int ai = 0; ai < 2; ++ai)
 #pragma unroll
@@ -191,7 +190,7 @@
 #pragma unroll
                     for (int bj = 0; bj < 2; ++bj)
 #pragma unroll
-                        for (int n = 0; n < 2; ++n) acc[ai][bj][m][n] *= f; } } }
+                        for (int n = 0; n < 2; ++n) acc[ai][bj][m][n] *= f; } }
         if constexpr (ALIGN_EPI) { if (wr == 0) PG8_BAR; }
         if constexpr (!Epi::AFTER_DRAIN) E(acc, cur, wr, wc, fr, fq);
         if (!has_next) break;
@@ -259,20 +258,23 @@
             } else if (seg >= 2) {
 #pragma unroll
                 for (int j = 0; j < 8; ++j) f[j] = sigm(f[j]);
+                u32x2 b; b.x = pack_u8x4(f[0], f[1], f[2], f[3]); b.y = pack_u8x4(f[4], f[5], f[6], f[7]);
+                *(u32x2*)(act + A_SA + (size_t)(seg - 2) * ((size_t)RT * 1024) + (size_t)row * 1024 + cc) = b;
+                return;
             }
             u32x4 w; w.x = pk2(f[0], f[1]); w.y = pk2(f[2], f[3]); w.z = pk2(f[4], f[5]); w.w = pk2(f[6], f[7]);
             *(u32x4*)((bf16_t*)(act + A_V + (size_t)seg * ((size_t)RT * 1024 * 2)) + (size_t)row * 1024 + cc) = w;
         }
     } else if constexpr (KIND == EK_CO) {
-        u32x4* p = (u32x4*)((bf16_t*)(act + A_SA) + (size_t)row * 1024 + col); const u32x4 g = *p;
-        u32x4 w; w.x = pk2(v0[0] * bflo(g.x), v0[1] * bfhi(g.x)); w.y = pk2(v0[2] * bflo(g.y), v0[3] * bfhi(g.y));
-        w.z = pk2(v1[0] * bflo(g.z), v1[1] * bfhi(g.z)); w.w = pk2(v1[2] * bflo(g.w), v1[3] * bfhi(g.w));
-        *p = w;
+        const u32x2 g = *(const u32x2*)(act + A_SA + (size_t)row * 1024 + col);
+        u32x4 w; w.x = pk2(v0[0] * u8f(g.x, 0), v0[1] * u8f(g.x, 1)); w.y = pk2(v0[2] * u8f(g.x, 2), v0[3] * u8f(g.x, 3));
+        w.z = pk2(v1[0] * u8f(g.y, 0), v1[1] * u8f(g.y, 1)); w.w = pk2(v1[2] * u8f(g.y, 2), v1[3] * u8f(g.y, 3));
+        *(u32x4*)((bf16_t*)(act + A_SB) + (size_t)row * 1024 + col) = w;
     } else if constexpr (KIND == EK_RO) {
-        const u32x4 t = *(const u32x4*)((bf16_t*)(act + A_SA) + (size_t)row * 1024 + col);
-        u32x4* p = (u32x4*)((bf16_t*)(act + A_SB) + (size_t)row * 1024 + col); const u32x4 g = *p;
-        u32x4 w; w.x = pk2(bflo(t.x) + v0[0] * bflo(g.x), bfhi(t.x) + v0[1] * bfhi(g.x)); w.y = pk2(bflo(t.y) + v0[2] * bflo(g.y), bfhi(t.y) + v0[3] * bfhi(g.y));
-        w.z = pk2(bflo(t.z) + v1[0] * bflo(g.z), bfhi(t.z) + v1[1] * bfhi(g.z)); w.w = pk2(bflo(t.w) + v1[2] * bflo(g.w), bfhi(t.w) + v1[3] * bfhi(g.w));
+        u32x4* p = (u32x4*)((bf16_t*)(act + A_SB) + (size_t)row * 1024 + col); const u32x4 t = *p;
+        const u32x2 g = *(const u32x2*)(act + A_SA + (size_t)RT * 1024 + (size_t)row * 1024 + col);
+        u32x4 w; w.x = pk2(bflo(t.x) + v0[0] * u8f(g.x, 0), bfhi(t.x) + v0[1] * u8f(g.x, 1)); w.y = pk2(bflo(t.y) + v0[2] * u8f(g.x, 2), bfhi(t.y) + v0[3] * u8f(g.x, 3));
+        w.z = pk2(bflo(t.z) + v1[0] * u8f(g.y, 0), bfhi(t.z) + v1[1] * u8f(g.y, 1)); w.w = pk2(bflo(t.w) + v1[2] * u8f(g.y, 2), bfhi(t.w) + v1[3] * u8f(g.y, 3));
         *p = w;
     } else if constexpr (KIND == EK_WO) {
         u32x4 w; w.x = pk2(v0[0], v0[1]); w.y = pk2(v0[2], v0[3]); w.z = pk2(v1[0], v1[1]); w.w = pk2(v1[2], v1[3]);
@@ -452,30 +454,22 @@
     }
 };
 
-struct EpiP3 {
-    static constexpr bool AFTER_DRAIN = false;
-    Ctx c;
-    __device__ __forceinline__ void operator()(const f32x4 (&acc)[2][2][4][2], const pg8::Unit& u, int wr, int wc, int fr, int fq) const {
-        if (u.sel == 0) { Epi<EK_CO> e{c}; e(acc, u, wr, wc, fr, fq); } else { Epi<EK_RO> e{c}; e(acc, u, wr, wc, fr, fq); }
-    }
-};
-
-template <int KIND, int N, int K, int NI, class BigEpi = Epi<KIND>, bool ALIGN = false, bool HNORM = false, bool DO_BIG = true, bool DO_SMALL = true, int LDA = K, int LDB = K, bool P3 = false>
-__device__ __forceinline__ void gemm_all(const Ctx& c, LAS unsigned char* lds, const bf16_t* A, const bf16_t* Bt, const bf16_t* A2 = nullptr, const bf16_t* Bt2 = nullptr) {
+template <int KIND, int N, int K, int NI, class BigEpi = Epi<KIND>, bool ALIGN = false, bool HNORM = false>
+__device__ __forceinline__ void gemm_all(const Ctx& c, LAS unsigned char* lds, const bf16_t* A, const bf16_t* Bt) {
     {
-    if constexpr (DO_BIG) {
+    {
     pg8::StaticOrder S; S.init(MP, N, gridDim.x, blockIdx.x);
     BigEpi E{c};
-    pg8::Gemm g{A, Bt, MP, N, K, (const float*)(c.ws + WS_SSQ), A2, Bt2, CD / 64};
-    pg8::gemm_phase<BigEpi, ALIGN, true, HNORM, P3>(lds, g, S, E);
-    __syncthreads();
-    }
-    if constexpr (DO_SMALL) {
+    pg8::Gemm g{A, Bt, MP, N, K, (const float*)(c.ws + WS_SSQ)};
+    pg8::gemm_phase<BigEpi, ALIGN, true, HNORM>(lds, g, S, E);
+    __syncthreads();
+    }
+    {
     const int tid = otid(), wid = __builtin_amdgcn_readfirstlane(tid >> 6), lane = tid & 63, fr = lane & 15, fq = lane >> 4;
     LAS f32x4* red = (LAS f32x4*)lds;
     constexpr int nitems = 8 * (N / 32), kw = K / 8, KS = kw / 32, KB = KS > 4 ? 4 : KS;
-    const unsigned toff = (unsigned)((fr * LDA + wid * kw + 8 * fq) * 2);
-    const unsigned tb0 = (unsigned)((pg8::perm32(fr) * LDB + wid * kw + 8 * fq) * 2), tb1 = (unsigned)((pg8::perm32(16 + fr) * LDB + wid * kw + 8 * fq) * 2);
+    const unsigned toff = (unsigned)((fr * K + wid * kw + 8 * fq) * 2);
+    const unsigned tb0 = (unsigned)((pg8::perm32(fr) * K + wid * kw + 8 * fq) * 2), tb1 = (unsigned)((pg8::perm32(16 + fr) * K + wid * kw + 8 * fq) * 2);
     for (int base = blockIdx.x * NI; base < nitems; base += gridDim.x * NI) {
         f32x4 a0[NI], a1[NI];
 #pragma unroll
@@ -485,7 +479,7 @@
             bf16x8 af[NI][KB], b0[NI][KB], b1[NI][KB];
 #pragma unroll
             for (int q = 0; q < NI; ++q) { const int item = base + q, mt = item & 7, ng = item >> 3;
-                const char* ap = (const char*)(A + (size_t)(MP + mt * 16) * LDA) + (size_t)k0 * 64; const char* bp = (const char*)(Bt + (size_t)(ng * 32) * LDB) + (size_t)k0 * 64;
+                const char* ap = (const char*)(A + (size_t)(MP + mt * 16) * K) + (size_t)k0 * 64; const char* bp = (const char*)(Bt + (size_t)(ng * 32) * K) + (size_t)k0 * 64;
 #pragma unroll
                 for (int ks = 0; ks < KB; ++ks) { af[q][ks] = *(const bf16x8*)(ap + ks * 64 + toff); b0[q][ks] = *(const bf16x8*)(bp + ks * 64 + tb0); b1[q][ks] = *(const bf16x8*)(bp + ks * 64 + tb1); } }
 #pragma unroll
@@ -516,7 +510,7 @@
     if (n < 2048) { const int base = n < 1536 ? 1024 : 1536, cc = n - base, h = cc >> 7, d = cc & 127; return base + h * 128 + 2 * (d & 63) + (d >> 6); }
     return n;
 }
-struct WItem { const float* W; bf16_t* WT; int K, N, r; bool mapin; int ld; };
+struct WItem { const float* W; bf16_t* WT; int K, N, r; bool mapin; };
 __device__ __forceinline__ void wt_load(const WItem& w, int lane, f32x4 (&v)[8]) {
     const int nblk = w.N / 32, kb = w.r / nblk, nb = w.r % nblk, k0 = 64 * kb, n0 = 32 * nb, kr = lane >> 3, seg = lane & 7;
     const float* wp = w.W + (size_t)(k0 + kr) * w.N + n0 + seg * 4;
@@ -533,7 +527,7 @@
     for (int j = 0; j < 4; ++j) { const int n = (lane >> 3) + 8 * j; const LAS float* s = scr + (8 * ch) * 33 + n;
         u32x4 o; o.x = pk2(s[0 * 33], s[1 * 33]); o.y = pk2(s[2 * 33], s[3 * 33]); o.z = pk2(s[4 * 33], s[5 * 33]); o.w = pk2(s[6 * 33], s[7 * 33]);
         const int dn = w.mapin ? map_in(n0 + n) : (n0 + n);
-        *(u32x4*)(w.WT + (size_t)dn * w.ld + k0 + 8 * ch) = o; }
+        *(u32x4*)(w.WT + (size_t)dn * w.K + k0 + 8 * ch) = o; }
     LDS_WAIT();
 }
 constexpr int WI_IN = (DM / 64) * (NIN / 32);
@@ -542,12 +536,12 @@
 
 __device__ __forceinline__ void wt_pair(const Ctx& c, int p, int lane, LAS float* scr) {
     int r = 2 * p; WItem w;
-    if (r < WI_IN) { w.W = c.w_in; w.WT = (bf16_t*)(c.ws + WS_WIN); w.K = DM; w.N = NIN; w.mapin = true; w.ld = DM; }
-    else if ((r -= WI_IN) < WI_CO) { w.W = c.w_co; w.WT = (bf16_t*)(c.ws + WS_WCO2); w.K = CD; w.N = DM; w.mapin = false; w.ld = DM; }
-    else if ((r -= WI_CO) < WI_RO) { w.W = c.w_ro; w.WT = (bf16_t*)(c.ws + WS_WRO); w.K = DM; w.N = DM; w.mapin = false; w.ld = DM; }
-    else if ((r -= WI_RO) < WI_O) { w.W = c.w_o; w.WT = (bf16_t*)(c.ws + WS_WO); w.K = DM; w.N = DM; w.mapin = false; w.ld = DM; }
-    else if ((r -= WI_O) < WI_UP) { w.W = c.w_up; w.WT = (bf16_t*)(c.ws + WS_WUP); w.K = DM; w.N = FF; w.mapin = false; w.ld = DM; }
-    else { r -= WI_UP; w.W = c.w_dn; w.WT = (bf16_t*)(c.ws + WS_WDN); w.K = FF; w.N = DM; w.mapin = false; w.ld = FF; }
+    if (r < WI_IN) { w.W = c.w_in; w.WT = (bf16_t*)(c.ws + WS_WIN); w.K = DM; w.N = NIN; w.mapin = true; }
+    else if ((r -= WI_IN) < WI_CO) { w.W = c.w_co; w.WT = (bf16_t*)(c.ws + WS_WCO); w.K = CD; w.N = DM; w.mapin = false; }
+    else if ((r -= WI_CO) < WI_RO) { w.W = c.w_ro; w.WT = (bf16_t*)(c.ws + WS_WRO); w.K = DM; w.N = DM; w.mapin = false; }
+    else if ((r -= WI_RO) < WI_O) { w.W = c.w_o; w.WT = (bf16_t*)(c.ws + WS_WO); w.K = DM; w.N = DM; w.mapin = false; }
+    else if ((r -= WI_O) < WI_UP) { w.W = c.w_up; w.WT = (bf16_t*)(c.ws + WS_WUP); w.K = DM; w.N = FF; w.mapin = false; }
+    else { r -= WI_UP; w.W = c.w_dn; w.WT = (bf16_t*)(c.ws + WS_WDN); w.K = FF; w.N = DM; w.mapin = false; }
     WItem w1 = w; w.r = r; w1.r = r + 1;
     f32x4 va[8], vb[8];
     wt_load(w, lane, va); wt_load(w1, lane, vb);
@@ -766,7 +760,7 @@
 __device__ __forceinline__ void conv_prompt_item(const Ctx& c, LAS unsigned char* lds, int item) {
     const int tid = otid(), wid = tid >> 6, lane = tid & 63, b = item >> 6, t0 = (item & 63) * 32;
     unsigned char* act = c.ws + WS_ACT;
-    const bf16_t* U = (const bf16_t*)(act + A_U) + (size_t)b * SEQ * 512; bf16_t* AA = (bf16_t*)c.out + AA_OFF + (size_t)b * SEQ * 1024;
+    const bf16_t* U = (const bf16_t*)(act + A_U) + (size_t)b * SEQ * 512; bf16_t* AA = (bf16_t*)(act + A_AACT) + (size_t)b * SEQ * 512;
     LAS bf16_t* sU = (LAS bf16_t*)lds; LAS float* sC = (LAS float*)(lds + 63488);
     {
         u32x4 uv[8];
@@ -806,7 +800,7 @@
 #pragma unroll
         for (int j = 0; j < 4; ++j) { y0[j] = y0[j] * sigm(y0[j]); y1[j] = y1[j] * sigm(y1[j]); }
         u32x2 w0, w1; w0.x = pk2(y0.x, y0.y); w0.y = pk2(y0.z, y0.w); w1.x = pk2(y1.x, y1.y); w1.y = pk2(y1.z, y1.w);
-        bf16_t* dst = AA + (size_t)(t0 + rr) * 1024;
+        bf16_t* dst = AA + (size_t)(t0 + rr) * 512;
         *(u32x2*)(dst + lane * 4) = w0; *(u32x2*)(dst + 256 + lane * 4) = w1;
     }
     if (t0 == SEQ - 32) {
@@ -837,7 +831,7 @@
     const float var = block_sum(d * d, red, tid) * (1.0f / CD);
     float y = d * (1.0f / sqrtf(var + EPS)) * c.ln_w[tid] + c.ln_b[tid];
     y = y * sigm(y);
-    ((bf16_t*)c.out + AA_OFF)[(size_t)(MP + b) * 1024 + tid] = (bf16_t)(pk2(y, 0.f) & 0xffffu);
+    ((bf16_t*)(act + A_AACT))[(size_t)(MP + b) * 512 + tid] = (bf16_t)(pk2(y, 0.f) & 0xffffu);
     __syncthreads();
 }
 
@@ -967,13 +961,8 @@
     xcd_barrier(xb);
     phase2(c, lds, 0);
     xcd_barrier(xb);
-    {
-        const bf16_t* AAC = (const bf16_t*)c.out + AA_OFF; const bf16_t* WCO = (const bf16_t*)(c.ws + WS_WCO2);
-        const bf16_t* OG = (const bf16_t*)c.out; const bf16_t* WRO = (const bf16_t*)(c.ws + WS_WRO);
-        gemm_all<EK_RO, DM, DM, 1, EpiP3, true, true, true, false, DM, DM, true>(c, lds, AAC, WCO, OG, WRO);
-        gemm_all<EK_CO, DM, CD, 1, Epi<EK_CO>, false, false, false, true, DM, DM>(c, lds, AAC, WCO);
-        gemm_all<EK_RO, DM, DM, 1, Epi<EK_RO>, false, false, false, true>(c, lds, OG, WRO);
-    }
+    gemm_all<EK_CO, DM, CD, 1, Epi<EK_CO>, true>(c, lds, (const bf16_t*)(act + A_AACT), (const bf16_t*)(c.ws + WS_WCO));
+    gemm_all<EK_RO, DM, DM, 1, Epi<EK_RO>, true, true>(c, lds, (const bf16_t*)c.out, (const bf16_t*)(c.ws + WS_WRO));
     xcd_barrier(xb);
     gemm_all<EK_WO, DM, DM, 1, EpiWoFused>(c, lds, (const bf16_t*)(act + A_SB), (const bf16_t*)(c.ws + WS_WO));
     xcd_barrier(xb);
```
